# Optimization experiments

Measured on AMD Instinct MI355X. Metric: run time of the kernel, lower is better.

The kernel has to match this reference:

```python
import math
import jax, jax.numpy as jnp
from jax import lax
import numpy as np


D_MODEL = 2048
BATCH = 8
SEQ = 2048
DEPTH = 2

GRID_W = 64
CTX_LEN = 256
MIX_WIDTH = D_MODEL
ATT_WIDTH = MIX_WIDTH // 2
ATT_V_DIM = 128
ATT_QK_DIM = 64
ATT_HEADS = ATT_WIDTH // ATT_V_DIM
MLSTM_WIDTH = MIX_WIDTH - ATT_WIDTH
MLSTM_V_DIM = 256
MLSTM_QK_DIM = 128
MLSTM_HEADS = MLSTM_WIDTH // MLSTM_V_DIM
MLSTM_CHUNK = 64
CONV_WIDTH = 3
GATE_SOFTCAP = 15.0
ROPE_BASE = 10000.0
Q_BLOCK = 128
EPS = 1e-6

IN_SPLITS = (
    ATT_HEADS * 2 * ATT_QK_DIM,
    ATT_HEADS * 2 * ATT_QK_DIM,
    ATT_WIDTH,
    ATT_WIDTH,
    MLSTM_HEADS * MLSTM_QK_DIM,
    MLSTM_HEADS * MLSTM_QK_DIM,
    MLSTM_WIDTH,
    MLSTM_WIDTH,
    MLSTM_WIDTH,
    4 * MLSTM_HEADS,
)
IN_COLS = sum(IN_SPLITS)


def rms_norm(x, w):
    xf = x.astype(jnp.float32)
    y = xf * lax.rsqrt(jnp.mean(xf * xf, axis=-1, keepdims=True) + EPS)
    return (y * w.astype(jnp.float32)).astype(x.dtype)


def split_cols(p):
    idx = np.cumsum(IN_SPLITS)[:-1].tolist()
    return jnp.split(p, idx, axis=-1)


def axial_rope_tables(n_tokens):
    rows = n_tokens // GRID_W
    row = jnp.repeat(jnp.arange(rows), GRID_W).astype(jnp.float32)
    col = jnp.tile(jnp.arange(GRID_W), rows).astype(jnp.float32)
    n_freq = ATT_QK_DIM // 4
    inv = ROPE_BASE ** (-jnp.arange(n_freq, dtype=jnp.float32) / n_freq)
    ang = jnp.concatenate([row[:, None] * inv, col[:, None] * inv], axis=-1)
    return jnp.cos(ang), jnp.sin(ang)


def apply_rope(x, cos, sin):
    xf = x.astype(jnp.float32)
    x1, x2 = xf[..., 0::2], xf[..., 1::2]
    c = cos[:, None, None, :]
    s = sin[:, None, None, :]
    out = jnp.stack([x1 * c - x2 * s, x1 * s + x2 * c], axis=-1).reshape(x.shape)
    return out.astype(x.dtype)


def diff_softmax_mix(q, k, v, lam):
    s = jnp.einsum('bqhcd,bkhcd->bhcqk', q, k).astype(jnp.float32) * (ATT_QK_DIM ** -0.5)
    p = jax.nn.softmax(s, axis=-1)
    a = p[:, :, 0] - lam * p[:, :, 1]
    return jnp.einsum('bhqk,bkhe->bqhe', a.astype(v.dtype), v)


def diff_attention_branch(lat, ctx, lam_q1, lam_k1, lam_q2, lam_k2, subln_w, layer_idx, need_ctx_out):
    q, k, v, g = lat
    qc, kc, vc, gc = ctx
    B, T = q.shape[:2]
    f32 = jnp.float32
    lam_init = 0.8 - 0.6 * math.exp(-0.3 * layer_idx)
    lam = (jnp.exp(jnp.sum(lam_q1.astype(f32) * lam_k1.astype(f32)))
           - jnp.exp(jnp.sum(lam_q2.astype(f32) * lam_k2.astype(f32))) + lam_init)
    qk_heads = lambda t: t.reshape(t.shape[0], t.shape[1], ATT_HEADS, 2, ATT_QK_DIM)
    v_heads = lambda t: t.reshape(t.shape[0], t.shape[1], ATT_HEADS, ATT_V_DIM)
    cos, sin = axial_rope_tables(T)
    q = apply_rope(qk_heads(q), cos, sin)
    k = apply_rope(qk_heads(k), cos, sin)
    kc, vc = qk_heads(kc), v_heads(vc)
    k_all = jnp.concatenate([kc, k], axis=1)
    v_all = jnp.concatenate([vc, v_heads(v)], axis=1)
    n_blocks = T // Q_BLOCK
    q_blocks = jnp.swapaxes(q.reshape(B, n_blocks, Q_BLOCK, ATT_HEADS, 2, ATT_QK_DIM), 0, 1)
    o = lax.map(lambda qb: diff_softmax_mix(qb, k_all, v_all, lam), q_blocks)
    o = jnp.swapaxes(o, 0, 1).reshape(B, T, ATT_HEADS, ATT_V_DIM)

    def finish(o, gate):
        o = rms_norm(o, subln_w) * (1.0 - lam_init)
        return o.reshape(o.shape[0], o.shape[1], ATT_WIDTH) * jax.nn.silu(gate)

    y = finish(o, g)
    yc = finish(diff_softmax_mix(qk_heads(qc), kc, vc, lam), gc) if need_ctx_out else None
    return y, yc


def short_conv(x, w, b):
    pad = CONV_WIDTH // 2
    T = x.shape[1]
    xp = jnp.pad(x, ((0, 0), (pad, pad), (0, 0)))
    y = b
    for j in range(CONV_WIDTH):
        y = y + w[j] * xp[:, j:j + T]
    return y


def mlstm_chunkwise(q, k, v, ig, lf, state):
    B, H, T, _ = q.shape
    dv = v.shape[-1]
    nc = T // MLSTM_CHUNK

    def chunks(t):
        return jnp.moveaxis(t.reshape(B, H, nc, MLSTM_CHUNK, *t.shape[3:]), 2, 0)

    tril = jnp.tril(jnp.ones((MLSTM_CHUNK, MLSTM_CHUNK), dtype=bool))

    def step(carry, xs):
        C, n, m = carry
        qc, kc, vc, ic, fc = xs
        b = jnp.cumsum(fc, axis=-1)
        logw = jnp.where(tril, b[..., :, None] - b[..., None, :] + ic[..., None, :], -jnp.inf)
        inter = b + m[..., None]
        m_row = jnp.maximum(inter, jnp.max(logw, axis=-1))
        w = jnp.exp(logw - m_row[..., None])
        s = jnp.einsum('bhld,bhsd->bhls', qc, kc) * w
        sc = jnp.exp(inter - m_row)
        numer = sc[..., None] * jnp.einsum('bhld,bhde->bhle', qc, C) + jnp.einsum('bhls,bhse->bhle', s, vc)
        denom = sc * jnp.einsum('bhld,bhd->bhl', qc, n) + jnp.sum(s, axis=-1)
        h = numer / jnp.maximum(jnp.abs(denom), jnp.exp(-m_row))[..., None]
        b_last = b[..., -1]
        g = b_last[..., None] - b + ic
        m_new = jnp.maximum(b_last + m, jnp.max(g, axis=-1))
        wk = jnp.exp(g - m_new[..., None])
        decay = jnp.exp(b_last + m - m_new)
        C_new = decay[..., None, None] * C + jnp.einsum('bhsd,bhse->bhde', wk[..., None] * kc, vc)
        n_new = decay[..., None] * n + jnp.einsum('bhs,bhsd->bhd', wk, kc)
        return (C_new, n_new, m_new), h

    state, h = lax.scan(step, state, (chunks(q), chunks(k), chunks(v), chunks(ig), chunks(lf)))
    h = jnp.moveaxis(h, 0, 2).reshape(B, H, T, dv)
    return h, state


def mlstm_branch(lat, ctx, conv_w, conv_b, i_bias, f_bias, head_norm_w, need_ctx_out):
    f32 = jnp.float32

    def prep(q, k, v, gates):
        qk = jax.nn.silu(short_conv(jnp.concatenate([q, k], axis=-1), conv_w, conv_b))
        q, k = jnp.split(qk, 2, axis=-1)
        B, T = q.shape[:2]
        heads = lambda t, d: t.reshape(B, T, MLSTM_HEADS, d).transpose(0, 2, 1, 3).astype(f32)
        q = heads(q, MLSTM_QK_DIM)
        k = heads(k, MLSTM_QK_DIM) * (MLSTM_QK_DIM ** -0.5)
        v = heads(v, MLSTM_V_DIM)
        gp = gates.astype(f32).reshape(B, T, 2, 2, MLSTM_HEADS)
        cap = lambda t: GATE_SOFTCAP * jnp.tanh(t / GATE_SOFTCAP)
        ig = cap(gp[:, :, 0] + i_bias.astype(f32))
        lf = jax.nn.log_sigmoid(cap(gp[:, :, 1] + f_bias.astype(f32)))
        return q, k, v, ig.transpose(2, 0, 3, 1), lf.transpose(2, 0, 3, 1)

    ql, kl, vl, igl, lfl = prep(lat[0], lat[1], lat[2], lat[5])
    qc, kc, vc, igc, lfc = prep(ctx[0], ctx[1], ctx[2], ctx[5])
    B = ql.shape[0]
    h_lat, h_ctx = [], []
    for d in range(2):
        flip = (lambda t: jnp.flip(t, axis=2)) if d == 1 else (lambda t: t)
        state0 = (jnp.zeros((B, MLSTM_HEADS, MLSTM_QK_DIM, MLSTM_V_DIM), f32),
                  jnp.zeros((B, MLSTM_HEADS, MLSTM_QK_DIM), f32),
                  jnp.zeros((B, MLSTM_HEADS), f32))
        hc, state = mlstm_chunkwise(flip(qc), flip(kc), flip(vc), flip(igc[d]), flip(lfc[d]), state0)
        hl, _ = mlstm_chunkwise(flip(ql), flip(kl), flip(vl), flip(igl[d]), flip(lfl[d]), state)
        h_lat.append(flip(hl))
        h_ctx.append(flip(hc))

    def finish(h, o, g):
        Bh, H, T, dv = h.shape
        h = rms_norm(h.transpose(0, 2, 1, 3), head_norm_w.reshape(H, dv)).reshape(Bh, T, H * dv)
        return h.astype(o.dtype) * jax.nn.sigmoid(o) * jax.nn.silu(g)

    y = finish(h_lat[0] + h_lat[1], lat[3], lat[4])
    yc = finish(h_ctx[0] + h_ctx[1], ctx[3], ctx[4]) if need_ctx_out else None
    return y, yc


def hybrid_layer(x, xc, mod, mod_c, w_in, w_out, norm_pre, norm_post,
                 lam_q1, lam_k1, lam_q2, lam_k2, attn_subln,
                 conv_w, conv_b, i_bias, f_bias, mlstm_norm, layer_idx, need_ctx_out):
    shift, scale, gate = jnp.split(mod, 3, axis=-1)
    shift_c, scale_c, gate_c = jnp.split(mod_c, 3, axis=-1)
    h = rms_norm(x, norm_pre) * (1.0 + scale[:, None]) + shift[:, None]
    hc = rms_norm(xc, norm_pre) * (1.0 + scale_c) + shift_c
    pl = split_cols(h @ w_in)
    pc = split_cols(hc @ w_in)
    ya, yac = diff_attention_branch(pl[:4], pc[:4], lam_q1, lam_k1, lam_q2, lam_k2,
                                    attn_subln, layer_idx, need_ctx_out)
    ym, ymc = mlstm_branch(pl[4:], pc[4:], conv_w, conv_b, i_bias, f_bias, mlstm_norm, need_ctx_out)
    y = jnp.concatenate([ya, ym], axis=-1) @ w_out
    x = x + gate[:, None] * rms_norm(y, norm_post)
    if need_ctx_out:
        yc = jnp.concatenate([yac, ymc], axis=-1) @ w_out
        xc = xc + gate_c * rms_norm(yc, norm_post)
    return x, xc


def setup_inputs(seed: int = 0) -> dict:
    key = jax.random.key(seed)
    ks = jax.random.split(key, 20)
    f32 = jnp.float32
    nrm = lambda k, shape: jax.random.normal(k, shape, dtype=f32)
    return {
        'x': nrm(ks[0], (BATCH, SEQ, D_MODEL)),
        'c': nrm(ks[1], (BATCH, D_MODEL)),
        'ctx': nrm(ks[2], (BATCH, CTX_LEN, D_MODEL)),
        'c_ctx': nrm(ks[3], (D_MODEL,)),
        'w_ada': nrm(ks[4], (DEPTH, D_MODEL, 3 * D_MODEL)) * (0.5 * D_MODEL ** -0.5),
        'b_ada': nrm(ks[5], (DEPTH, 3 * D_MODEL)) * 0.02,
        'norm_pre': 1.0 + 0.05 * nrm(ks[6], (DEPTH, D_MODEL)),
        'norm_post': 1.0 + 0.05 * nrm(ks[7], (DEPTH, D_MODEL)),
        'w_in': nrm(ks[8], (DEPTH, D_MODEL, IN_COLS)) * (D_MODEL ** -0.5),
        'w_out': nrm(ks[9], (DEPTH, MIX_WIDTH, D_MODEL)) * (MIX_WIDTH ** -0.5),
        'lam_q1': 0.1 * nrm(ks[10], (DEPTH, ATT_QK_DIM)),
        'lam_k1': 0.1 * nrm(ks[11], (DEPTH, ATT_QK_DIM)),
        'lam_q2': 0.1 * nrm(ks[12], (DEPTH, ATT_QK_DIM)),
        'lam_k2': 0.1 * nrm(ks[13], (DEPTH, ATT_QK_DIM)),
        'attn_subln': 1.0 + 0.05 * nrm(ks[14], (DEPTH, ATT_V_DIM)),
        'conv_w': nrm(ks[15], (DEPTH, CONV_WIDTH, 2 * MLSTM_HEADS * MLSTM_QK_DIM)) * (CONV_WIDTH ** -0.5),
        'conv_b': 0.02 * nrm(ks[16], (DEPTH, 2 * MLSTM_HEADS * MLSTM_QK_DIM)),
        'i_bias': 0.1 * nrm(ks[17], (DEPTH, 2, MLSTM_HEADS)),
        'f_bias': jnp.linspace(3.0, 6.0, MLSTM_HEADS, dtype=f32) + 0.1 * nrm(ks[18], (DEPTH, 2, MLSTM_HEADS)),
        'mlstm_norm': 1.0 + 0.05 * nrm(ks[19], (DEPTH, MLSTM_WIDTH)),
    }


def reference(x, c, ctx, c_ctx, w_ada, b_ada, norm_pre, norm_post, w_in, w_out,
              lam_q1, lam_k1, lam_q2, lam_k2, attn_subln, conv_w, conv_b,
              i_bias, f_bias, mlstm_norm):
    xc = ctx
    sc = jax.nn.silu(c)
    sc_ctx = jax.nn.silu(c_ctx)
    for l in range(DEPTH):
        mod = sc @ w_ada[l] + b_ada[l]
        mod_c = sc_ctx @ w_ada[l] + b_ada[l]
        x, xc = hybrid_layer(x, xc, mod, mod_c, w_in[l], w_out[l], norm_pre[l], norm_post[l],
                             lam_q1[l], lam_k1[l], lam_q2[l], lam_k2[l], attn_subln[l],
                             conv_w[l], conv_b[l], i_bias[l], f_bias[l], mlstm_norm[l],
                             l, l < DEPTH - 1)
    return x
```

## Files before the change

kernel.hip:

```cpp
#include <hip/hip_runtime.h>
#include <hip/hip_cooperative_groups.h>
#include <stdint.h>
#include <math.h>

#define DEVI __device__ __forceinline__
typedef unsigned short bf16_t;

constexpr int DM = 2048, NBATCH = 8, SEQ = 2048, CTXL = 256;
constexpr int NLAT = NBATCH * SEQ, NCTX = NBATCH * CTXL, NTOK = NLAT + NCTX;
constexpr int INC = 8208, NP = 8192, MODW = 6144;
constexpr int C_QA = 0, C_KA = 1024, C_VA = 2048, C_GA = 3072, C_QB = 4096, C_KB = 4608, C_VB = 5120, C_OB = 6144, C_GB = 7168;
constexpr float EPS = 1e-6f;
constexpr int LDS_PHASE_BYTES = 155648;

constexpr size_t MiB = (size_t)1 << 20;
constexpr size_t WS_CTL = 0, WS_MOD = 1 * MiB, WS_SC = WS_MOD + 512 * 1024, WS_ROPE = 2 * MiB, WS_GATES = 3 * MiB, WS_WOUT = 8 * MiB,
                 WS_WIN = 24 * MiB, WS_XC = 56 * MiB, WS_H = 72 * MiB, WS_HM = 144 * MiB, WS_P = 216 * MiB, WS_END = 504 * MiB;

DEVI int opaque_tid() { int t = threadIdx.x; asm volatile("" : "+v"(t)); return t; }
DEVI float bf2f(bf16_t v) { return __uint_as_float(((unsigned)v) << 16); }
DEVI bf16_t f2bf(float f) { unsigned u = __float_as_uint(f); return (bf16_t)((u + 0x7fffu + ((u >> 16) & 1u)) >> 16); }
DEVI unsigned pk2(float lo, float hi) { return (unsigned)f2bf(lo) | ((unsigned)f2bf(hi) << 16); }
DEVI float wave_sum(float v) {
#pragma unroll
    for (int o = 32; o > 0; o >>= 1) v += __shfl_xor(v, o);
    return v;
}
DEVI float wave_max(float v) {
#pragma unroll
    for (int o = 32; o > 0; o >>= 1) v = fmaxf(v, __shfl_xor(v, o));
    return v;
}
DEVI float silu_f(float x) { return x / (1.f + expf(-x)); }
DEVI float sigmoid_f(float x) { return 1.f / (1.f + expf(-x)); }


DEVI void transpose_item(const float* __restrict__ W, int ldw, int K, int N, bf16_t* __restrict__ WT, float* scr, int item, int lane) {
    const int nblk = N / 32, kb = item / nblk, nb = item % nblk, k0 = 64 * kb, n0 = 32 * nb;
    float tv[32];
#pragma unroll
    for (int i = 0; i < 32; ++i) tv[i] = W[(size_t)(k0 + 2 * i + (lane >> 5)) * ldw + n0 + (lane & 31)];
#pragma unroll
    for (int i = 0; i < 32; ++i) scr[(2 * i + (lane >> 5)) * 33 + (lane & 31)] = tv[i];
    asm volatile("s_waitcnt lgkmcnt(0)" ::: "memory");
    const int c = lane & 7;
#pragma unroll
    for (int j = 0; j < 4; ++j) {
        const int n = (lane >> 3) + 8 * j; const float* s = scr + (8 * c) * 33 + n;
        uint4 o; o.x = pk2(s[0 * 33], s[1 * 33]); o.y = pk2(s[2 * 33], s[3 * 33]); o.z = pk2(s[4 * 33], s[5 * 33]); o.w = pk2(s[6 * 33], s[7 * 33]);
        *(uint4*)(WT + (size_t)(n0 + n) * K + k0 + 8 * c) = o;
    }
    asm volatile("s_waitcnt lgkmcnt(0)" ::: "memory");
}

namespace pg8 {
#define PG8_LAS __attribute__((address_space(3)))
typedef unsigned short bf16_t;
typedef short bf16x8 __attribute__((ext_vector_type(8)));
typedef float f32x4 __attribute__((ext_vector_type(4)));
typedef unsigned u32x4 __attribute__((ext_vector_type(4)));
constexpr int BM = 256, BK = 64, HALF = 128, HTB = HALF * BK * 2  , STAGE_BYTES = 8 * HTB, NXCD = 8, WGM = 8;

__host__ __device__ __forceinline__ int lds_byte(int r, int c) { const int st = (r >> 4) * 2 + (c >> 5), rr = r & 15, cc = c & 31, ob = rr * 64 + cc * 2; return st * 1024 + (ob ^ (((ob >> 9) & 1) << 5)); }
__host__ __device__ __forceinline__ void stage_rc(int b, int& R, int& C) { const int st = b / 1024, sb = b % 1024, swz = sb ^ (((sb >> 9) & 1) << 5); R = (st >> 1) * 16 + swz / 64; C = (st & 1) * 32 + (swz % 64) / 2; }
__host__ __device__ __forceinline__ int perm32(int rho) { const int n = rho >> 4, i = rho & 15; return 8 * (i >> 2) + 4 * n + (i & 3); }

struct Unit { int pm, pn; };
struct Gemm { const bf16_t* A; const bf16_t* Bt; int M, N, K; };

struct StaticOrder {
    int nM, nN, nwg, G, c;
    __host__ __device__ void init(int M, int N, int G_, int c_) { nM = M / BM; nN = N / BM; nwg = nM * nN; G = G_; c = c_; }
    __host__ __device__ bool next(int i, Unit& u) const {
        const long L = (long)i * G + c; if (L >= nwg) return false;
        int wgid = (int)L; { const int q = nwg / NXCD, r = nwg % NXCD, xcd = wgid % NXCD, off = wgid / NXCD; wgid = (xcd < r ? xcd * (q + 1) : r * (q + 1) + (xcd - r) * q) + off; }
        const int nig = WGM * nN, gid = wgid / nig, fm = gid * WGM, gsz = (nM - fm) < WGM ? (nM - fm) : WGM;
        u.pm = fm + ((wgid % nig) % gsz); u.pn = (wgid % nig) / gsz; return true;
    }
    __device__ __forceinline__ void a_ready(const Unit&) const {}
    __device__ __forceinline__ void done(const Unit&) const {}
};

__device__ __forceinline__ unsigned cvt_pk_bf16(float lo, float hi) { unsigned r; asm volatile("v_cvt_pk_bf16_f32 %0, %1, %2" : "=v"(r) : "v"(lo), "v"(hi)); return r; }

struct EpiBf16 {
    static constexpr bool PERM = true, AFTER_DRAIN = false;
    bf16_t* O; int ldc;
    __device__ __forceinline__ void operator()(const f32x4 (&acc)[2][2][4][2], const Unit& u, int wr, int wc, int fr, int fq) const {
        const int row0 = u.pm * BM + wr * 64 + fr, col0 = u.pn * BM + wc * 32 + 8 * fq;
#pragma unroll
        for (int ai = 0; ai < 2; ++ai)
#pragma unroll
            for (int m = 0; m < 4; ++m) { bf16_t* rowp = O + (size_t)(row0 + ai * HALF + m * 16) * ldc + col0;
#pragma unroll
                for (int bj = 0; bj < 2; ++bj) { const f32x4 v0 = acc[ai][bj][m][0], v1 = acc[ai][bj][m][1];
                    u32x4 w; w.x = cvt_pk_bf16(v0[0], v0[1]); w.y = cvt_pk_bf16(v0[2], v0[3]); w.z = cvt_pk_bf16(v1[0], v1[1]); w.w = cvt_pk_bf16(v1[2], v1[3]);
                    *(u32x4*)(rowp + bj * HALF) = w; } }
    }
};
struct EpiInProj {
    static constexpr bool PERM = true, AFTER_DRAIN = false;
    bf16_t* O; int ldc; const float* rope;
    __device__ __forceinline__ void operator()(const f32x4 (&acc)[2][2][4][2], const Unit& u, int wr, int wc, int fr, int fq) const {
        const int row0 = u.pm * BM + wr * 64 + fr, col0 = u.pn * BM + wc * 32 + 8 * fq;
        const bool do_rope = (u.pn < 8) && (u.pm < 64);
        const float qsc = (u.pn < 4) ? 0.18033688011112042f : 1.f;
#pragma unroll
        for (int ai = 0; ai < 2; ++ai)
#pragma unroll
            for (int m = 0; m < 4; ++m) { const int row = row0 + ai * HALF + m * 16; bf16_t* rowp = O + (size_t)row * ldc + col0;
                f32x4 cs01 = {1.f, 0.f, 1.f, 0.f}, cs23 = {1.f, 0.f, 1.f, 0.f};
                if (do_rope) { const int pos = (wc & 1) ? (row & 63) : ((row >> 6) & 31); const f32x4* rp = (const f32x4*)(rope + (size_t)(pos * 16 + 4 * fq) * 2); cs01 = rp[0]; cs23 = rp[1]; }
#pragma unroll
                for (int bj = 0; bj < 2; ++bj) { f32x4 v0 = acc[ai][bj][m][0], v1 = acc[ai][bj][m][1];
                    if (do_rope) {
                        const float a0 = v0[0] * cs01[0] - v0[1] * cs01[1], a1 = v0[0] * cs01[1] + v0[1] * cs01[0];
                        const float a2 = v0[2] * cs01[2] - v0[3] * cs01[3], a3 = v0[2] * cs01[3] + v0[3] * cs01[2];
                        const float b0 = v1[0] * cs23[0] - v1[1] * cs23[1], b1 = v1[0] * cs23[1] + v1[1] * cs23[0];
                        const float b2 = v1[2] * cs23[2] - v1[3] * cs23[3], b3 = v1[2] * cs23[3] + v1[3] * cs23[2];
                        v0 = (f32x4){a0, a1, a2, a3}; v1 = (f32x4){b0, b1, b2, b3};
                    }
                    v0 = v0 * qsc; v1 = v1 * qsc;
                    u32x4 w; w.x = cvt_pk_bf16(v0[0], v0[1]); w.y = cvt_pk_bf16(v0[2], v0[3]); w.z = cvt_pk_bf16(v1[0], v1[1]); w.w = cvt_pk_bf16(v1[2], v1[3]);
                    *(u32x4*)(rowp + bj * HALF) = w; } }
    }
};

template <class Epi, class Sched, bool ALIGN_EPI = false, bool SP2 = false>
__device__ __forceinline__ void gemm_phase(PG8_LAS unsigned char* lds, const Gemm g, const Sched& S, const Epi& E) {
    const int tid = opaque_tid(), wid = __builtin_amdgcn_readfirstlane(tid >> 6), lane = tid & 63, wr = wid >> 2, wc = wid & 3, fr = lane & 15, fq = lane >> 4;
    const int K = g.K, nt = K / BK;
    unsigned voffA[2], voffB[2];
#pragma unroll
    for (int i = 0; i < 2; ++i) { int R, C; stage_rc(tid * 16 + i * 8192, R, C); const int Rb = Epi::PERM ? ((R & ~31) + perm32(R & 31)) : R;
        voffA[i] = (unsigned)(R * K + C) * 2u; voffB[i] = (unsigned)(Rb * K + C) * 2u; }
    const size_t kstep = (size_t)(BK * 2);
    const size_t hstep = (size_t)HALF * K * 2;
    const size_t tstep = 2 * hstep;
    const unsigned ldsw = (unsigned)wid * 1024u;
    const int aoff = lds_byte(wr * 64 + fr, fq * 8), boff = lds_byte(wc * 32 + fr, fq * 8);
#define PG8_SA(b, h) (((b) * 2 + (h)) * HTB)
#define PG8_SB(b, h) ((4 + (b) * 2 + (h)) * HTB)
#define PG8_STAGE(bufoff, gbase, voff) do { _Pragma("unroll") for (int _i = 0; _i < 2; ++_i) \
        __builtin_amdgcn_global_load_lds((const unsigned*)((const char*)(gbase) + (voff)[_i]), (PG8_LAS unsigned*)(lds + (bufoff) + ldsw + _i * 8192), 16, 0, 0); } while (0)
#define PG8_LDA(dst, b, h) do { _Pragma("unroll") for (int m = 0; m < 4; ++m) _Pragma("unroll") for (int k = 0; k < 2; ++k) dst[m][k] = *(const PG8_LAS bf16x8*)(lds + PG8_SA(b, h) + aoff + m * 2048 + k * 1024); } while (0)
#define PG8_LDB(dst, b, h) do { _Pragma("unroll") for (int n = 0; n < 2; ++n) _Pragma("unroll") for (int k = 0; k < 2; ++k) dst[n][k] = *(const PG8_LAS bf16x8*)(lds + PG8_SB(b, h) + boff + n * 2048 + k * 1024); } while (0)
#define PG8_MMA(ai, bj, At, Bt) do { __builtin_amdgcn_s_setprio(1); _Pragma("unroll") for (int m = 0; m < 4; ++m) _Pragma("unroll") for (int n = 0; n < 2; ++n) _Pragma("unroll") for (int k = 0; k < 2; ++k) \
        acc[ai][bj][m][n] = __builtin_amdgcn_mfma_f32_16x16x32_bf16(Bt[n][k], At[m][k], acc[ai][bj][m][n], 0, 0, 0); __builtin_amdgcn_s_setprio(0); } while (0)
#define PG8_WAIT_V(n) asm volatile("s_waitcnt vmcnt(" #n ")" ::: "memory")
#define PG8_WAIT_L(n) asm volatile("s_waitcnt lgkmcnt(" #n ")" ::: "memory")
#define PG8_BAR __builtin_amdgcn_s_barrier()
#define PG8_SCHED __builtin_amdgcn_sched_barrier(0)
    Unit cur, nxt; int ui = 0;
    if (!S.next(0, cur)) return;
    f32x4 acc[2][2][4][2];
#pragma unroll
    for (int a = 0; a < 2; ++a)
#pragma unroll
        for (int b = 0; b < 2; ++b)
#pragma unroll
            for (int m = 0; m < 4; ++m)
#pragma unroll
                for (int n = 0; n < 2; ++n) acc[a][b][m][n] = (f32x4){0.f, 0.f, 0.f, 0.f};
    bf16x8 At[4][2], B0[2][2], B1[2][2];
    const char* cA = (const char*)g.A + (size_t)cur.pm * tstep; const char* cB = (const char*)g.Bt + (size_t)cur.pn * tstep;
    S.a_ready(cur);
    if constexpr (SP2) {
        PG8_STAGE(PG8_SB(0, 0), cB, voffB); PG8_STAGE(PG8_SB(0, 1), cB + hstep, voffB); PG8_STAGE(PG8_SA(0, 0), cA, voffA); PG8_STAGE(PG8_SA(0, 1), cA + hstep, voffA);
        if (wr == 1) PG8_BAR;
        PG8_WAIT_V(2); PG8_BAR;
        PG8_STAGE(PG8_SB(1, 0), cB + kstep, voffB); PG8_STAGE(PG8_SA(1, 0), cA + kstep, voffA); PG8_STAGE(PG8_SB(1, 1), cB + hstep + kstep, voffB);
        PG8_WAIT_V(6); PG8_BAR;
    } else {
        PG8_STAGE(PG8_SB(0, 0), cB, voffB); PG8_STAGE(PG8_SA(0, 0), cA, voffA); PG8_STAGE(PG8_SB(0, 1), cB + hstep, voffB); PG8_STAGE(PG8_SA(0, 1), cA + hstep, voffA);
        if (wr == 1) PG8_BAR;
        PG8_WAIT_V(4); PG8_BAR;
        PG8_STAGE(PG8_SB(1, 0), cB + kstep, voffB); PG8_STAGE(PG8_SA(1, 0), cA + kstep, voffA); PG8_STAGE(PG8_SB(1, 1), cB + hstep + kstep, voffB);
        PG8_WAIT_V(6); PG8_BAR;
    }
    for (;;) {
        const bool has_next = S.next(ui + 1, nxt);
        const char* nA = has_next ? (const char*)g.A + (size_t)nxt.pm * tstep : cA; const char* nB = has_next ? (const char*)g.Bt + (size_t)nxt.pn * tstep : cB;
        for (int t = 0; t < nt; t += 2) {
            const bool last = (t == nt - 2);
            const char* a1 = cA + (size_t)(t + 1) * kstep;
            const char* a2 = last ? nA : cA + (size_t)(t + 2) * kstep; const char* b2 = last ? nB : cB + (size_t)(t + 2) * kstep;
            const char* a3 = a2 + kstep; const char* b3 = b2 + kstep;
            if (last && has_next) S.a_ready(nxt);
            if constexpr (SP2) {
            PG8_LDB(B0, 0, 0); PG8_LDB(B1, 0, 1); PG8_SCHED; PG8_LDA(At, 0, 0); PG8_STAGE(PG8_SA(1, 1), a1 + hstep, voffA);
            PG8_WAIT_V(8); PG8_WAIT_L(0); PG8_BAR; PG8_MMA(0, 0, At, B0); PG8_MMA(0, 1, At, B1); PG8_BAR; PG8_SCHED;
            PG8_LDA(At, 0, 1); PG8_STAGE(PG8_SB(0, 0), b2, voffB); PG8_STAGE(PG8_SB(0, 1), b2 + hstep, voffB); PG8_STAGE(PG8_SA(0, 0), a2, voffA);
            PG8_WAIT_V(8); PG8_WAIT_L(0); PG8_BAR; PG8_MMA(1, 0, At, B0); PG8_MMA(1, 1, At, B1); PG8_BAR; PG8_SCHED;
            PG8_LDB(B0, 1, 0); PG8_LDB(B1, 1, 1); PG8_SCHED; PG8_LDA(At, 1, 0); PG8_STAGE(PG8_SA(0, 1), a2 + hstep, voffA);
            PG8_WAIT_V(8); PG8_WAIT_L(0); PG8_BAR; PG8_MMA(0, 0, At, B0); PG8_MMA(0, 1, At, B1); PG8_BAR; PG8_SCHED;
            PG8_LDA(At, 1, 1); PG8_STAGE(PG8_SB(1, 0), b3, voffB); PG8_STAGE(PG8_SB(1, 1), b3 + hstep, voffB); PG8_STAGE(PG8_SA(1, 0), a3, voffA);
            PG8_WAIT_V(8); PG8_WAIT_L(0); PG8_BAR; PG8_MMA(1, 0, At, B0); PG8_MMA(1, 1, At, B1); PG8_BAR; PG8_SCHED;
            } else {
            PG8_LDB(B0, 0, 0); PG8_SCHED; PG8_LDA(At, 0, 0); PG8_STAGE(PG8_SA(1, 1), a1 + hstep, voffA);
            PG8_WAIT_L(8); PG8_BAR; PG8_WAIT_L(0); PG8_MMA(0, 0, At, B0); PG8_BAR; PG8_SCHED;
            PG8_LDB(B1, 0, 1); PG8_STAGE(PG8_SB(0, 0), b2, voffB);
            PG8_BAR; PG8_WAIT_L(0); PG8_MMA(0, 1, At, B1); PG8_BAR;
            PG8_LDA(At, 0, 1); PG8_STAGE(PG8_SA(0, 0), a2, voffA);
            PG8_BAR; PG8_WAIT_L(0); PG8_MMA(1, 0, At, B0); PG8_BAR; PG8_SCHED;
            PG8_STAGE(PG8_SB(0, 1), b2 + hstep, voffB);
            PG8_WAIT_V(6); PG8_BAR; PG8_MMA(1, 1, At, B1); PG8_BAR;
            PG8_LDB(B0, 1, 0); PG8_SCHED; PG8_LDA(At, 1, 0); PG8_STAGE(PG8_SA(0, 1), a2 + hstep, voffA);
            PG8_WAIT_L(8); PG8_BAR; PG8_WAIT_L(0); PG8_MMA(0, 0, At, B0); PG8_BAR; PG8_SCHED;
            PG8_LDB(B1, 1, 1); PG8_STAGE(PG8_SB(1, 0), b3, voffB);
            PG8_BAR; PG8_WAIT_L(0); PG8_MMA(0, 1, At, B1); PG8_BAR;
            PG8_LDA(At, 1, 1); PG8_STAGE(PG8_SA(1, 0), a3, voffA);
            PG8_BAR; PG8_WAIT_L(0); PG8_MMA(1, 0, At, B0); PG8_BAR; PG8_SCHED;
            PG8_STAGE(PG8_SB(1, 1), b3 + hstep, voffB);
            PG8_WAIT_V(6); PG8_BAR; PG8_MMA(1, 1, At, B1); PG8_BAR;
            }
        }
        if constexpr (ALIGN_EPI) { if (wr == 0) PG8_BAR; }
        if constexpr (!Epi::AFTER_DRAIN) { E(acc, cur, wr, wc, fr, fq); S.done(cur); }
        if (!has_next) break;
#pragma unroll
        for (int a = 0; a < 2; ++a)
#pragma unroll
            for (int b = 0; b < 2; ++b)
#pragma unroll
                for (int m = 0; m < 4; ++m)
#pragma unroll
                    for (int n = 0; n < 2; ++n) acc[a][b][m][n] = (f32x4){0.f, 0.f, 0.f, 0.f};
        cur = nxt; cA = nA; cB = nB; ++ui;
        if constexpr (ALIGN_EPI) { if (wr == 1) PG8_BAR; }
    }
    PG8_WAIT_V(0);
    if constexpr (!ALIGN_EPI) { if (wr == 0) PG8_BAR; }
    PG8_BAR;
    if constexpr (Epi::AFTER_DRAIN) { E.fused(acc, cur, wr, wc, fr, fq, lds, wid, lane); S.done(cur); }
#undef PG8_SA
#undef PG8_SB
#undef PG8_STAGE
#undef PG8_LDA
#undef PG8_LDB
#undef PG8_MMA
#undef PG8_WAIT_V
#undef PG8_WAIT_L
#undef PG8_BAR
#undef PG8_SCHED
}
}

namespace att {
using bf16x8 = __attribute__((ext_vector_type(8))) short;
using s16x4  = __attribute__((ext_vector_type(4))) short;
using f32x16 = __attribute__((ext_vector_type(16))) float;
using u32x4  = __attribute__((ext_vector_type(4))) unsigned;
constexpr int NW = 8, QBLK = 32, KVBLK = 64, QROWS = 128;
constexpr float SCALE = 0.125f, QPRESCALE = SCALE * 1.4426950408889634f, THRL = 8.f;
constexpr int SHM_V = KVBLK * 128 * 2, SHM_K = KVBLK * 128 * 2, SHM_ATTN = 2 * SHM_V + 2 * SHM_K + NW * 64 * 4;
#define KSWZ(row, colB) ((row) * 256 + ((colB) ^ (((row) & 7) << 4)))
#define SBAR() __builtin_amdgcn_sched_barrier(0)
__device__ __forceinline__ int crow(int r, int hi) { return (r & 3) + 8 * (r >> 2) + 4 * hi; }
__device__ __forceinline__ unsigned cvtpk(float lo, float hi) { unsigned r; asm volatile("v_cvt_pk_bf16_f32 %0, %1, %2" : "=v"(r) : "v"(lo), "v"(hi)); return r; }
__device__ __forceinline__ void partialSM(f32x16& p0, f32x16& p1, float& mhat, f32x16& negm, float& alpha) {
  float a = fmaxf(fmaxf(p0[0], p0[1]), p1[0]), b2 = fmaxf(fmaxf(p0[2], p0[3]), p1[1]); a = fmaxf(fmaxf(a, p1[2]), p1[3]);
#pragma unroll
  for (int r = 4; r < 16; r += 4) { a = fmaxf(fmaxf(a, p0[r]), p0[r + 1]); b2 = fmaxf(fmaxf(b2, p0[r + 2]), p0[r + 3]); a = fmaxf(fmaxf(a, p1[r]), p1[r + 1]); b2 = fmaxf(fmaxf(b2, p1[r + 2]), p1[r + 3]); }
  float rm = fmaxf(a, b2);
  { auto rr = __builtin_amdgcn_permlane32_swap(__float_as_uint(rm), __float_as_uint(rm), false, false);
    rm = fmaxf(__uint_as_float(rr[0]), __uint_as_float(rr[1])); }
  alpha = 1.f;
  if (__builtin_expect(__any(rm > THRL), 0)) {
    const float dl = fmaxf(rm, 0.f); mhat += dl;
#pragma unroll
    for (int r = 0; r < 16; ++r) { p0[r] -= dl; p1[r] -= dl; }
#pragma unroll
    for (int r = 0; r < 16; ++r) negm[r] = -mhat;
    alpha = __builtin_amdgcn_exp2f(-dl);
  }
#pragma unroll
  for (int r = 0; r < 16; ++r) p0[r] = __builtin_amdgcn_exp2f(p0[r]);
}
__device__ __forceinline__ void finishSM(f32x16& p0, f32x16& p1, float alpha, float& l_reg, bf16x8& pa0, bf16x8& pa1, bf16x8& pa2, bf16x8& pa3) {
#pragma unroll
  for (int r = 0; r < 16; ++r) p1[r] = __builtin_amdgcn_exp2f(p1[r]);
  float ps = 0;
#pragma unroll
  for (int r = 0; r < 16; ++r) ps += p0[r];
#pragma unroll
  for (int r = 0; r < 16; ++r) ps += p1[r];
  { auto rr = __builtin_amdgcn_permlane32_swap(__float_as_uint(ps), __float_as_uint(ps), false, false);
    ps = __uint_as_float(rr[0]) + __uint_as_float(rr[1]); }
  l_reg = l_reg * alpha + ps;
#define PK4(P, BASE, OUT) do { unsigned a0 = cvtpk(P[BASE + 0], P[BASE + 1]), a1 = cvtpk(P[BASE + 2], P[BASE + 3]);   \
    unsigned b0 = cvtpk(P[BASE + 4], P[BASE + 5]), b1 = cvtpk(P[BASE + 6], P[BASE + 7]);                              \
    auto r0 = __builtin_amdgcn_permlane32_swap(a0, b0, false, false); auto r1 = __builtin_amdgcn_permlane32_swap(a1, b1, false, false); \
    u32x4 w = {r0[0], r1[0], r0[1], r1[1]}; OUT = *reinterpret_cast<bf16x8*>(&w); } while (0)
  PK4(p0, 0, pa0); PK4(p0, 8, pa1); PK4(p1, 0, pa2); PK4(p1, 8, pa3);
#undef PK4
}
__device__ __forceinline__ void qkt(f32x16& p0, f32x16& p1, const char* Ks, const bf16x8* qr, const f32x16& negm, int r32, int hi, int sub) {
#pragma unroll
  for (int d0 = 0; d0 < 4; ++d0) { const int cb = (sub * 64 + d0 * 16 + hi * 8) * 2;
    const bf16x8 b0 = *reinterpret_cast<const bf16x8*>(Ks + KSWZ(r32, cb));
    const bf16x8 b1 = *reinterpret_cast<const bf16x8*>(Ks + KSWZ(32 + r32, cb));
    if (d0 == 0) { p0 = __builtin_amdgcn_mfma_f32_32x32x16_bf16(b0, qr[0], negm, 0, 0, 0); p1 = __builtin_amdgcn_mfma_f32_32x32x16_bf16(b1, qr[0], negm, 0, 0, 0); }
    else { p0 = __builtin_amdgcn_mfma_f32_32x32x16_bf16(b0, qr[d0], p0, 0, 0, 0); p1 = __builtin_amdgcn_mfma_f32_32x32x16_bf16(b1, qr[d0], p1, 0, 0, 0); } }
}
__device__ __forceinline__ int v_st(int k, int c) { const int kk = (k & ~0xC) | ((k & 4) << 1) | ((k & 8) >> 1); return ((kk >> 3) * 4 + (c >> 5)) * 512 + ((kk & 7) * 32 + (c & 31)) * 2; }
__device__ __forceinline__ int v_rd_base(int lane) { return ((lane & 3) << 3) | (((lane >> 2) & 3) << 6) | (((lane >> 4) & 1) << 5) | (((lane >> 5) & 1) << 8); }
constexpr int v_rd_off(int d0, int ks, int half) { return d0 * 512 + ks * 4096 + half * 2048; }
template <int OFF> __device__ __forceinline__ s16x4 tr_read(int vb) {
  s16x4 r; asm volatile("ds_read_b64_tr_b16 %0, %1 offset:%2" : "=&v"(r) : "v"(vb), "i"(OFF) : "memory"); return r;
}
template <int D0> __device__ __forceinline__ void pv_one(f32x16& od, int vb, bf16x8 pa0, bf16x8 pa1, bf16x8 pa2, bf16x8 pa3) {
  const s16x4 l0 = tr_read<v_rd_off(D0, 0, 0)>(vb), h0 = tr_read<v_rd_off(D0, 0, 1)>(vb), l1 = tr_read<v_rd_off(D0, 1, 0)>(vb), h1 = tr_read<v_rd_off(D0, 1, 1)>(vb);
  const s16x4 l2 = tr_read<v_rd_off(D0, 2, 0)>(vb), h2 = tr_read<v_rd_off(D0, 2, 1)>(vb), l3 = tr_read<v_rd_off(D0, 3, 0)>(vb), h3 = tr_read<v_rd_off(D0, 3, 1)>(vb);
  asm volatile("s_waitcnt lgkmcnt(0)" ::: "memory"); SBAR();
#define PK(L, H) (bf16x8){L[0], L[1], L[2], L[3], H[0], H[1], H[2], H[3]}
  od = __builtin_amdgcn_mfma_f32_32x32x16_bf16(pa0, PK(l0, h0), od, 0, 0, 0);
  od = __builtin_amdgcn_mfma_f32_32x32x16_bf16(pa1, PK(l1, h1), od, 0, 0, 0);
  od = __builtin_amdgcn_mfma_f32_32x32x16_bf16(pa2, PK(l2, h2), od, 0, 0, 0);
  od = __builtin_amdgcn_mfma_f32_32x32x16_bf16(pa3, PK(l3, h3), od, 0, 0, 0);
#undef PK
}
__device__ __forceinline__ void pv_d0(f32x16* o, int vb, bf16x8 pa0, bf16x8 pa1, bf16x8 pa2, bf16x8 pa3) {
  pv_one<0>(o[0], vb, pa0, pa1, pa2, pa3); pv_one<1>(o[1], vb, pa0, pa1, pa2, pa3); pv_one<2>(o[2], vb, pa0, pa1, pa2, pa3); pv_one<3>(o[3], vb, pa0, pa1, pa2, pa3);
}
__device__ __forceinline__ long ktile_row(int b, int t) { return t < 4 ? (long)(NLAT + b * CTXL + 64 * t) : (long)(b * SEQ + 64 * (t - 4)); }

__device__ __forceinline__ void attn_unit(const bf16_t* __restrict__ Pm, bf16_t* __restrict__ Y, long qrow0, int b, int hh, int NT, float lam, float lam_init,
                                          const float* __restrict__ subln, char* lds) {
  const int tid = opaque_tid(), wid = tid >> 6, lane = tid & 63, r32 = lane & 31, hi = lane >> 5;
  const int sub = wid & 1, pr = wid >> 1;
  char* V_lds = lds; char* K_lds = lds + 2 * SHM_V;
  float* ws = (float*)(lds + 2 * SHM_V + 2 * SHM_K) + wid * 64; float* li_l = ws; float* al_l = ws + 32;
  float mhat = 0.f, l_reg = 0; f32x16 o[4] = {}; f32x16 negm = {}; bf16x8 qr[4];
  const bf16_t* Qw = Pm + (qrow0 + pr * QBLK + r32) * NP + C_QA + hh * 128 + sub * 64 + hi * 8;
#pragma unroll
  for (int d0 = 0; d0 < 4; ++d0) qr[d0] = *reinterpret_cast<const bf16x8*>(Qw + d0 * 16);
  const int sr = tid >> 4, sc = (tid & 15) * 8, vst0 = v_st(sr, sc), vst1 = v_st(32 + sr, sc);
  const int vb0 = (int)(uintptr_t)V_lds + v_rd_base(lane);
  const bf16_t* Kcol = Pm + C_KA + hh * 128 + sc; const bf16_t* Vcol = Pm + C_VA + hh * 128 + sc;
  struct { bf16x8 vs0, vs1, ks0, ks1; } sr_[1];
#define SLOAD(i, t) do { const long r0_ = ktile_row(b, (t)) + sr; \
    sr_[i].vs0 = *reinterpret_cast<const bf16x8*>(Vcol + r0_ * NP); sr_[i].vs1 = *reinterpret_cast<const bf16x8*>(Vcol + (r0_ + 32) * NP); \
    sr_[i].ks0 = *reinterpret_cast<const bf16x8*>(Kcol + r0_ * NP); sr_[i].ks1 = *reinterpret_cast<const bf16x8*>(Kcol + (r0_ + 32) * NP); } while (0)
#define SWRITE(bb, i) do { *(bf16x8*)(V_lds + (bb) * SHM_V + vst0) = sr_[i].vs0; *(bf16x8*)(V_lds + (bb) * SHM_V + vst1) = sr_[i].vs1; const int kc = sc * 2; \
    *(bf16x8*)(K_lds + (bb) * SHM_K + KSWZ(sr, kc)) = sr_[i].ks0; *(bf16x8*)(K_lds + (bb) * SHM_K + KSWZ(32 + sr, kc)) = sr_[i].ks1; } while (0)
#define SWAIT() asm volatile("s_waitcnt vmcnt(0)" ::: "memory")
#define RESC(a) do { if (__any((a) < 1.f)) { if (hi == 0) al_l[r32] = (a); asm volatile("s_waitcnt lgkmcnt(0)" ::: "memory"); \
    _Pragma("unroll") for (int d = 0; d < 4; ++d) _Pragma("unroll") for (int r = 0; r < 16; ++r) o[d][r] *= al_l[crow(r, hi)]; } } while (0)
  f32x16 pA0, pA1, pB0, pB1; float alA, alB; bf16x8 pa0, pa1, pa2, pa3;
  constexpr int SE = 0, SO = 0;
  SLOAD(SE, 0); asm volatile("s_waitcnt vmcnt(0)" ::: "memory"); SWRITE(0, SE); __syncthreads();
  qkt(pA0, pA1, K_lds, qr, negm, r32, hi, sub); partialSM(pA0, pA1, mhat, negm, alA);
  SLOAD(SO, 1);
  SWAIT(); SWRITE(1, SO); __syncthreads();
  for (int j = 1; j + 1 < NT; j += 2) {
    SBAR(); qkt(pB0, pB1, K_lds + SHM_K, qr, negm, r32, hi, sub);
    finishSM(pA0, pA1, alA, l_reg, pa0, pa1, pa2, pa3); SBAR();
    SLOAD(SO, j + 1); SBAR();
    pv_d0(o, vb0, pa0, pa1, pa2, pa3); partialSM(pB0, pB1, mhat, negm, alB);
    __syncthreads(); SWAIT(); SWRITE(0, SE);
    RESC(alB); __syncthreads();
    SBAR(); qkt(pA0, pA1, K_lds, qr, negm, r32, hi, sub);
    finishSM(pB0, pB1, alB, l_reg, pa0, pa1, pa2, pa3); SBAR();
    SLOAD(SE, j + 2); SBAR();
    pv_d0(o, vb0 + SHM_V, pa0, pa1, pa2, pa3); partialSM(pA0, pA1, mhat, negm, alA);
    __syncthreads(); SWAIT(); SWRITE(1, SO);
    RESC(alA); __syncthreads();
  }
  SBAR(); qkt(pB0, pB1, K_lds + SHM_K, qr, negm, r32, hi, sub);
  finishSM(pA0, pA1, alA, l_reg, pa0, pa1, pa2, pa3); SBAR();
  pv_d0(o, vb0, pa0, pa1, pa2, pa3); partialSM(pB0, pB1, mhat, negm, alB);
  __syncthreads(); RESC(alB);
  finishSM(pB0, pB1, alB, l_reg, pa0, pa1, pa2, pa3); SBAR();
  pv_d0(o, vb0 + SHM_V, pa0, pa1, pa2, pa3);
  if (hi == 0) li_l[r32] = l_reg; asm volatile("s_waitcnt lgkmcnt(0)" ::: "memory");
  const float fac = sub ? lam : 1.f;
#pragma unroll
  for (int r = 0; r < 16; ++r) { const float rl = fac * __builtin_amdgcn_rcpf(li_l[crow(r, hi)]);
#pragma unroll
    for (int d0 = 0; d0 < 4; ++d0) o[d0][r] *= rl; }
  __syncthreads();
  float* XB = (float*)lds + pr * 4096;
  if (sub == 1) {
#pragma unroll
    for (int d0 = 0; d0 < 4; ++d0)
#pragma unroll
      for (int r = 0; r < 16; ++r) XB[(d0 * 16 + r) * 64 + lane] = o[d0][r];
  }
  __syncthreads();
  if (sub == 0) {
    float ss[16];
#pragma unroll
    for (int r = 0; r < 16; ++r) { float a = 0.f;
#pragma unroll
      for (int d0 = 0; d0 < 4; ++d0) { o[d0][r] -= XB[(d0 * 16 + r) * 64 + lane]; a += o[d0][r] * o[d0][r]; }
      ss[r] = a; }
#pragma unroll
    for (int r = 0; r < 16; ++r) {
#pragma unroll
      for (int off = 1; off < 32; off <<= 1) ss[r] += __shfl_xor(ss[r], off);
      ss[r] = rsqrtf(ss[r] * (1.f / 128.f) + EPS) * (1.f - lam_init);
    }
    float sw[4];
#pragma unroll
    for (int d0 = 0; d0 < 4; ++d0) sw[d0] = subln[d0 * 32 + r32];
#pragma unroll
    for (int r = 0; r < 16; ++r) { const long row = qrow0 + pr * QBLK + crow(r, hi);
      const bf16_t* gp = Pm + row * NP + C_GA + hh * 128 + r32; bf16_t* yp = Y + row * DM + hh * 128 + r32;
#pragma unroll
      for (int d0 = 0; d0 < 4; ++d0) { const float g = bf2f(gp[d0 * 32]); yp[d0 * 32] = f2bf(o[d0][r] * ss[r] * sw[d0] * (g / (1.f + __expf(-g)))); } }
  }
  __syncthreads();
#undef SLOAD
#undef SWRITE
#undef SWAIT
#undef RESC
}
__device__ __forceinline__ void attn_phase(const bf16_t* __restrict__ Pm, bf16_t* __restrict__ Y, const float* lq1, const float* lk1, const float* lq2, const float* lk2,
                                           const float* __restrict__ subln, float lam_init, bool ctx_out, unsigned* qcnt  ,
                                           volatile __attribute__((address_space(3))) unsigned* bcast, char* lds) {
  const int tid = opaque_tid(), lane = tid & 63;
  const float lam = expf(wave_sum(lq1[lane] * lk1[lane])) - expf(wave_sum(lq2[lane] * lk2[lane])) + lam_init;
  const int G = gridDim.x, bx = blockIdx.x; const int vcu = (G % 8 == 0) ? (bx % 8) * (G / 8) + bx / 8 : bx;
  const int g0 = (G == 256) ? (vcu >> 5) : (bx & 7);
  const int nun = 128 + (ctx_out ? 16 : 0);
  for (int gi = 0; gi < 8; ++gi) {
    const int g = (g0 + gi) & 7;
    for (;;) {
      if (tid == 0) bcast[0] = __hip_atomic_fetch_add(qcnt + 64 * g, 1u, __ATOMIC_RELAXED, __HIP_MEMORY_SCOPE_AGENT);
      __syncthreads();
      const int u = (int)bcast[0];
      __syncthreads();
      if (u >= nun) break;
      if (u < 128) { const int bh = g * 8 + (u >> 4), qb = u & 15, b = bh >> 3, hh = bh & 7; attn_unit(Pm, Y, (long)b * SEQ + qb * QROWS, b, hh, 36, lam, lam_init, subln, lds); }
      else { const int v = u - 128, bh = g * 8 + (v >> 1), qb = v & 1, b = bh >> 3, hh = bh & 7; attn_unit(Pm, Y, (long)NLAT + b * CTXL + qb * QROWS, b, hh, 4, lam, lam_init, subln, lds); }
    }
  }
}
#undef KSWZ
#undef SBAR
}

namespace mls {
using bf16x8 = __attribute__((ext_vector_type(8))) short;
using s16x4  = __attribute__((ext_vector_type(4))) short;
using f32x4  = __attribute__((ext_vector_type(4))) float;
constexpr int QSTRB = 272, SSTRB = 144;
constexpr int VSTRB = 528;
constexpr int L_Q = 0, L_K = L_Q + 64 * QSTRB, L_V = L_K + 64 * QSTRB, L_S = L_V + 64 * VSTRB, L_CT = L_S + 64 * SSTRB, L_SM = L_CT + 256 * QSTRB, L_END = L_SM + 8192;
static_assert(L_END <= LDS_PHASE_BYTES && (L_K % 16) == 0 && (L_V % 16) == 0 && (L_S % 16) == 0 && (L_CT % 16) == 0 && (L_SM % 16) == 0, "mlstm LDS map");
__device__ __forceinline__ f32x4 mfma16(bf16x8 a, bf16x8 b, f32x4 c) { return __builtin_amdgcn_mfma_f32_16x16x32_bf16(a, b, c, 0, 0, 0); }
struct TrPair { s16x4 lo, hi; };
__device__ __forceinline__ TrPair tr_issue(unsigned addr, int rsb) {
  TrPair t;
  asm volatile("ds_read_b64_tr_b16 %0, %1" : "=&v"(t.lo) : "v"(addr) : "memory");
  asm volatile("ds_read_b64_tr_b16 %0, %1" : "=&v"(t.hi) : "v"(addr + 4u * (unsigned)rsb) : "memory");
  return t;
}
__device__ __forceinline__ bf16x8 tr_pack(const TrPair& t) { return (bf16x8){t.lo[0], t.lo[1], t.lo[2], t.lo[3], t.hi[0], t.hi[1], t.hi[2], t.hi[3]}; }
#define TR_PIN(t) asm volatile("" : "+v"((t).lo), "+v"((t).hi))
__device__ __forceinline__ float wave_scan_incl(float v) {
  v += __builtin_bit_cast(float, __builtin_amdgcn_update_dpp(0, __builtin_bit_cast(int, v), 0x111, 0xF, 0xF, false));
  v += __builtin_bit_cast(float, __builtin_amdgcn_update_dpp(0, __builtin_bit_cast(int, v), 0x112, 0xF, 0xF, false));
  v += __builtin_bit_cast(float, __builtin_amdgcn_update_dpp(0, __builtin_bit_cast(int, v), 0x114, 0xF, 0xF, false));
  v += __builtin_bit_cast(float, __builtin_amdgcn_update_dpp(0, __builtin_bit_cast(int, v), 0x118, 0xF, 0xF, false));
  v += __builtin_bit_cast(float, __builtin_amdgcn_update_dpp(0, __builtin_bit_cast(int, v), 0x142, 0xA, 0xF, false));
  v += __builtin_bit_cast(float, __builtin_amdgcn_update_dpp(0, __builtin_bit_cast(int, v), 0x143, 0xC, 0xF, false));
  return v;
}
__device__ __forceinline__ float fast_tanh(float x) { return 1.f - 2.f * __builtin_amdgcn_rcpf(1.f + __expf(2.f * x)); }

__device__ __forceinline__ void tr_v4(unsigned base, TrPair& a0, TrPair& a1, TrPair& b0, TrPair& b1, TrPair& c0, TrPair& c1, TrPair& d0, TrPair& d1) {
  asm volatile(
    "ds_read_b64_tr_b16 %0, %16\n\tds_read_b64_tr_b16 %1, %16 offset:2112\n\tds_read_b64_tr_b16 %2, %16 offset:16896\n\tds_read_b64_tr_b16 %3, %16 offset:19008\n\t"
    "ds_read_b64_tr_b16 %4, %16 offset:32\n\tds_read_b64_tr_b16 %5, %16 offset:2144\n\tds_read_b64_tr_b16 %6, %16 offset:16928\n\tds_read_b64_tr_b16 %7, %16 offset:19040\n\t"
    "ds_read_b64_tr_b16 %8, %16 offset:64\n\tds_read_b64_tr_b16 %9, %16 offset:2176\n\tds_read_b64_tr_b16 %10, %16 offset:16960\n\tds_read_b64_tr_b16 %11, %16 offset:19072\n\t"
    "ds_read_b64_tr_b16 %12, %16 offset:96\n\tds_read_b64_tr_b16 %13, %16 offset:2208\n\tds_read_b64_tr_b16 %14, %16 offset:16992\n\tds_read_b64_tr_b16 %15, %16 offset:19104\n\t"
    "s_waitcnt lgkmcnt(0)"
    : "=&v"(a0.lo), "=&v"(a0.hi), "=&v"(a1.lo), "=&v"(a1.hi), "=&v"(b0.lo), "=&v"(b0.hi), "=&v"(b1.lo), "=&v"(b1.hi),
      "=&v"(c0.lo), "=&v"(c0.hi), "=&v"(c1.lo), "=&v"(c1.hi), "=&v"(d0.lo), "=&v"(d0.hi), "=&v"(d1.lo), "=&v"(d1.hi)
    : "v"(base) : "memory");
}
__device__ __forceinline__ bf16x8 scale_frag(const TrPair& t, const float4 wa, const float4 wb) {
  const float f0 = bf2f((bf16_t)t.lo[0]) * wa.x, f1 = bf2f((bf16_t)t.lo[1]) * wa.y, f2 = bf2f((bf16_t)t.lo[2]) * wa.z, f3 = bf2f((bf16_t)t.lo[3]) * wa.w;
  const float f4 = bf2f((bf16_t)t.hi[0]) * wb.x, f5 = bf2f((bf16_t)t.hi[1]) * wb.y, f6 = bf2f((bf16_t)t.hi[2]) * wb.z, f7 = bf2f((bf16_t)t.hi[3]) * wb.w;
  return __builtin_bit_cast(bf16x8, make_uint4(pk2(f0, f1), pk2(f2, f3), pk2(f4, f5), pk2(f6, f7)));
}

__device__ __forceinline__ void mlstm_unit(const bf16_t* __restrict__ Pm, const bf16_t* __restrict__ QKC  , const float* __restrict__ GATES,
                                           bf16_t* __restrict__ HM, const float* __restrict__ i_bias, const float* __restrict__ f_bias,
                                           int b, int head, int dir, bool ctx_out, char* lds) {
  const int tid = opaque_tid(), wid = __builtin_amdgcn_readfirstlane(tid >> 6), lane = tid & 63, lr = lane & 15, kg = lane >> 4;
  char* q_lds = lds + L_Q; char* k_lds = lds + L_K; char* v_lds = lds + L_V; char* s_lds = lds + L_S; char* ct_lds = lds + L_CT;
  float* bl = (float*)(lds + L_SM); float* bsp = bl + 64; float* av = bsp + 64; float* wkl = av + 64; float* qn = wkl + 64; float* nvec = qn + 64; float* rs = nvec + 128; float* npart = rs + 1024;
  const unsigned lds0 = (unsigned)(uintptr_t)lds;
  const unsigned trq = (unsigned)((8 * kg + (lr >> 2)) * QSTRB + (4 * (lr & 3)) * 2), trv = (unsigned)((8 * kg + (lr >> 2)) * VSTRB + (4 * (lr & 3)) * 2);
  if (tid < 128) nvec[tid] = 0.f;
  const float ibias = i_bias[dir * 4 + head], fbias = f_bias[dir * 4 + head];
  const int chg = tid & 31, rg = tid >> 5; const bool isk = chg >= 16;
  const int qkcol = 1024 + (isk ? 512 : 0) + head * 128 + (chg & 15) * 8;
  const int vrow = tid >> 3, vch = tid & 7;
  uint4 pq0, pq1, pq2, pq3, pv0, pv1, pv2, pv3; float pgi, pgf;
#define MLS_LOAD(c_) do { const int c__ = (c_); const bool ic_ = c__ < 4; const int T_ = ic_ ? CTXL : SEQ, cc_ = ic_ ? c__ : c__ - 4; \
    const long rb_ = ic_ ? (long)(NLAT + b * CTXL) : (long)b * SEQ; const int t0_ = dir ? (T_ - 64 * (cc_ + 1)) : 64 * cc_; \
    { const bf16_t* qp_ = QKC + (rb_ + t0_ + rg) * DM + qkcol; pq0 = *(const uint4*)qp_; pq1 = *(const uint4*)(qp_ + 16 * DM); pq2 = *(const uint4*)(qp_ + 32 * DM); pq3 = *(const uint4*)(qp_ + 48 * DM); } \
    { const uint4* vp_ = (const uint4*)(Pm + (rb_ + t0_ + vrow) * NP + C_VB + head * 256 + vch * 32); pv0 = vp_[0]; pv1 = vp_[1]; pv2 = vp_[2]; pv3 = vp_[3]; } \
    const float* gr_ = GATES + (rb_ + t0_ + (dir ? 63 - lane : lane)) * 16; pgi = gr_[dir * 4 + head]; pgf = gr_[8 + dir * 4 + head]; } while (0)
  MLS_LOAD(0);
  f32x4 Cacc[16];
#pragma unroll
  for (int e = 0; e < 16; ++e) Cacc[e] = (f32x4){0.f, 0.f, 0.f, 0.f};
  float gprev = 0.f;
  __syncthreads();
  for (int c = 0; c < 36; ++c) {
    const bool isctx = c < 4; const int T = isctx ? CTXL : SEQ, cc = isctx ? c : c - 4;
    const long rowbase = isctx ? (long)(NLAT + b * CTXL) : (long)b * SEQ;
    const int t0 = dir ? (T - 64 * (cc + 1)) : 64 * cc;
    const bool need_h = ctx_out || !isctx;
    float gamma, wk_l;
    {
      const float igv = 15.f * fast_tanh((pgi + ibias) * (1.f / 15.f));
      const float fc = 15.f * fast_tanh((pgf + fbias) * (1.f / 15.f));
      const float lfv = fminf(fc, 0.f) - __logf(1.f + __expf(-fabsf(fc)));
      const float bcum = wave_scan_incl(lfv);
      const float b63 = __builtin_bit_cast(float, __builtin_amdgcn_readlane(__builtin_bit_cast(int, bcum), 63));
      gamma = __expf(b63); wk_l = __expf(b63 - bcum + igv);
      if (wid == 0) { bl[lane] = bcum; bsp[lane] = bcum - igv; av[lane] = __expf(bcum); wkl[lane] = wk_l; }
      if (c > 0 && tid < 128) nvec[tid] = gprev * nvec[tid] + (npart[tid] + npart[128 + tid]) + (npart[256 + tid] + npart[384 + tid]);
    }
#pragma unroll
    for (int eblk = 0; eblk < 16; ++eblk) { uint2 w_; w_.x = pk2(Cacc[eblk][0], Cacc[eblk][1]); w_.y = pk2(Cacc[eblk][2], Cacc[eblk][3]);
      *(uint2*)(ct_lds + (eblk * 16 + lr) * QSTRB + (wid * 16 + 4 * kg) * 2) = w_; }
    { char* dst = (isk ? k_lds : q_lds) + (chg & 15) * 16;
      *(uint4*)(dst + (dir ? 63 - rg : rg) * QSTRB) = pq0; *(uint4*)(dst + (dir ? 47 - rg : rg + 16) * QSTRB) = pq1;
      *(uint4*)(dst + (dir ? 31 - rg : rg + 32) * QSTRB) = pq2; *(uint4*)(dst + (dir ? 15 - rg : rg + 48) * QSTRB) = pq3; }
    { char* dst = v_lds + (dir ? 63 - vrow : vrow) * VSTRB + vch * 64;
      *(uint4*)dst = pv0; *(uint4*)(dst + 16) = pv1; *(uint4*)(dst + 32) = pv2; *(uint4*)(dst + 48) = pv3; }
    if (c + 1 < 36) MLS_LOAD(c + 1);
    __syncthreads();
    if (need_h) {
      const int lblk = wid >> 1;
#pragma unroll
      for (int u2 = 0; u2 < 2; ++u2) {
        const int sblk = 2 * (wid & 1) + u2;
        if (sblk <= lblk) {
          f32x4 acc = {0.f, 0.f, 0.f, 0.f};
#pragma unroll
          for (int ks = 0; ks < 4; ++ks) {
            const bf16x8 ka = *(const bf16x8*)(k_lds + (sblk * 16 + lr) * QSTRB + (ks * 32 + 8 * kg) * 2);
            const bf16x8 qb = *(const bf16x8*)(q_lds + (lblk * 16 + lr) * QSTRB + (ks * 32 + 8 * kg) * 2);
            acc = mfma16(ka, qb, acc);
          }
          const int l = lblk * 16 + lr; const float blv = bl[l];
          float v4[4]; float sum = 0.f;
#pragma unroll
          for (int r = 0; r < 4; ++r) { const int sidx = sblk * 16 + 4 * kg + r; const float w = (sidx <= l) ? __expf(blv - bsp[sidx]) : 0.f; v4[r] = acc[r] * w; sum += v4[r]; }
          uint2 w; w.x = pk2(v4[0], v4[1]); w.y = pk2(v4[2], v4[3]);
          *(uint2*)(s_lds + l * SSTRB + (sblk * 16 + 4 * kg) * 2) = w;
          rs[(sblk * 4 + kg) * 64 + l] = sum;
        } else if ((lblk == 0 && sblk == 1) || (lblk == 2 && sblk == 3)) {
          *(uint2*)(s_lds + (lblk * 16 + lr) * SSTRB + (sblk * 16 + 4 * kg) * 2) = make_uint2(0u, 0u);
        }
      }
      { const int l = tid >> 3, part = tid & 7; float a = 0.f;
        const unsigned* qp = (const unsigned*)(q_lds + l * QSTRB + part * 32);
#pragma unroll
        for (int i = 0; i < 8; ++i) { const unsigned wd = qp[i]; a += __uint_as_float(wd << 16) * nvec[part * 16 + 2 * i] + __uint_as_float(wd & 0xffff0000u) * nvec[part * 16 + 2 * i + 1]; }
        a += __builtin_bit_cast(float, __builtin_amdgcn_update_dpp(0, __builtin_bit_cast(int, a), 0xB1, 0xF, 0xF, false));
        a += __builtin_bit_cast(float, __builtin_amdgcn_update_dpp(0, __builtin_bit_cast(int, a), 0x4E, 0xF, 0xF, false));
        a += __builtin_bit_cast(float, __builtin_amdgcn_update_dpp(0, __builtin_bit_cast(int, a), 0x141, 0xF, 0xF, false));
        if (part == 0) qn[l] = a; }
    }
    __syncthreads();
    if (need_h) {
      const int lblk = wid >> 1, l = lblk * 16 + lr, eh = wid & 1;
      float d = av[l] * qn[l];
      for (int sb = 0; sb <= lblk; ++sb) d += (rs[(sb * 4 + 0) * 64 + l] + rs[(sb * 4 + 1) * 64 + l]) + (rs[(sb * 4 + 2) * 64 + l] + rs[(sb * 4 + 3) * 64 + l]);
      const float a_l = av[l], dinv = 1.f / fmaxf(fabsf(d), 1.f);
      bf16x8 qb[4];
#pragma unroll
      for (int ks = 0; ks < 4; ++ks) qb[ks] = *(const bf16x8*)(q_lds + l * QSTRB + (ks * 32 + 8 * kg) * 2);
      const bf16x8 sb0 = *(const bf16x8*)(s_lds + l * SSTRB + (8 * kg) * 2);
      bf16x8 sb1 = sb0; if (lblk >= 2) sb1 = *(const bf16x8*)(s_lds + l * SSTRB + (32 + 8 * kg) * 2);
      const int t = dir ? (t0 + 63 - l) : (t0 + l);
      bf16_t* hp = HM + ((size_t)dir * NTOK + rowbase + t) * 1024 + head * 256 + eh * 128 + 4 * kg;
#pragma unroll
      for (int half = 0; half < 2; ++half) {
        TrPair a0, a1, b0, b1, c0, c1, d0, d1;
        tr_v4(lds0 + L_V + trv + (unsigned)((eh * 8 + half * 4) * 32), a0, a1, b0, b1, c0, c1, d0, d1);
        __builtin_amdgcn_sched_barrier(0);
#define MLS_HTILE(ti, VA0, VA1) do { const int eblk = eh * 8 + half * 4 + (ti); f32x4 acc1 = {0.f, 0.f, 0.f, 0.f}, acc2 = {0.f, 0.f, 0.f, 0.f}; \
          _Pragma("unroll") for (int ks = 0; ks < 4; ++ks) { const bf16x8 ca = *(const bf16x8*)(ct_lds + (eblk * 16 + lr) * QSTRB + (ks * 32 + 8 * kg) * 2); acc1 = mfma16(ca, qb[ks], acc1); } \
          acc2 = mfma16(tr_pack(VA0), sb0, acc2); if (lblk >= 2) acc2 = mfma16(tr_pack(VA1), sb1, acc2); \
          uint2 w_; w_.x = pk2((a_l * acc1[0] + acc2[0]) * dinv, (a_l * acc1[1] + acc2[1]) * dinv); w_.y = pk2((a_l * acc1[2] + acc2[2]) * dinv, (a_l * acc1[3] + acc2[3]) * dinv); \
          *(uint2*)(hp + (half * 4 + (ti)) * 16) = w_; } while (0)
        MLS_HTILE(0, a0, a1); MLS_HTILE(1, b0, b1); MLS_HTILE(2, c0, c1); MLS_HTILE(3, d0, d1);
#undef MLS_HTILE
      }
    }
    {
      bf16x8 kA0, kA1;
      { TrPair ka0, ka1; const unsigned ak = lds0 + L_K + trq + (unsigned)(wid * 32);
        asm volatile("ds_read_b64_tr_b16 %0, %4\n\tds_read_b64_tr_b16 %1, %4 offset:1088\n\tds_read_b64_tr_b16 %2, %4 offset:8704\n\tds_read_b64_tr_b16 %3, %4 offset:9792\n\ts_waitcnt lgkmcnt(0)"
                     : "=&v"(ka0.lo), "=&v"(ka0.hi), "=&v"(ka1.lo), "=&v"(ka1.hi) : "v"(ak) : "memory");
        const float4 w0 = *(const float4*)(wkl + 8 * kg), w1 = *(const float4*)(wkl + 8 * kg + 4), w2 = *(const float4*)(wkl + 32 + 8 * kg), w3 = *(const float4*)(wkl + 36 + 8 * kg);
        kA0 = scale_frag(ka0, w0, w1); kA1 = scale_frag(ka1, w2, w3); }
#pragma unroll
      for (int q4 = 0; q4 < 4; ++q4) {
        TrPair a0, a1, b0, b1, c0, c1, d0, d1;
        tr_v4(lds0 + L_V + trv + (unsigned)(q4 * 128), a0, a1, b0, b1, c0, c1, d0, d1);
        __builtin_amdgcn_sched_barrier(0);
#define MLS_CUPD(ti, V0, V1) do { f32x4 cc_ = Cacc[q4 * 4 + (ti)] * gamma; cc_ = mfma16(kA0, tr_pack(V0), cc_); cc_ = mfma16(kA1, tr_pack(V1), cc_); Cacc[q4 * 4 + (ti)] = cc_; } while (0)
        MLS_CUPD(0, a0, a1); MLS_CUPD(1, b0, b1); MLS_CUPD(2, c0, c1); MLS_CUPD(3, d0, d1);
#undef MLS_CUPD
      }
      { const int dd = tid & 127, sq = tid >> 7; float a = 0.f; const bf16_t* kp = (const bf16_t*)k_lds + (sq * 16) * (QSTRB / 2) + dd;
#pragma unroll
        for (int si = 0; si < 16; ++si) a += bf2f(kp[si * (QSTRB / 2)]) * wkl[sq * 16 + si];
        npart[sq * 128 + dd] = a; }
      gprev = gamma;
    }
    __syncthreads();
  }
#undef MLS_LOAD
}
__device__ __forceinline__ void qkconv_phase(const bf16_t* __restrict__ Pm, bf16_t* __restrict__ QKC, const float* __restrict__ conv_w, const float* __restrict__ conv_b) {
  const int tid = opaque_tid(), lane = tid & 63, wave = tid >> 6;
  const int gw = blockIdx.x * 8 + wave, ngw = gridDim.x * 8;
  const int half = gw & 1, c0 = half * 512 + lane * 8;
  float cw0[8], cw1[8], cw2[8], cbv[8];
#pragma unroll
  for (int i = 0; i < 8; ++i) { cw0[i] = conv_w[c0 + i]; cw1[i] = conv_w[1024 + c0 + i]; cw2[i] = conv_w[2048 + c0 + i]; cbv[i] = conv_b[c0 + i]; }
  const float osc = half ? 0.08838834764831845f : 1.f;
  for (int it = gw >> 1; it < NTOK / 8; it += ngw >> 1) {
    const int r0 = it * 8; const bool isl = r0 < NLAT; const int seq0 = isl ? (r0 / SEQ) * SEQ : NLAT + ((r0 - NLAT) / CTXL) * CTXL, T = isl ? SEQ : CTXL;
    uint4 x[10];
#pragma unroll
    for (int r = 0; r < 10; ++r) { const int t = r0 - seq0 - 1 + r; x[r] = (t >= 0 && t < T) ? *(const uint4*)(Pm + (size_t)(seq0 + t) * NP + C_QB + c0) : make_uint4(0u, 0u, 0u, 0u); }
#pragma unroll
    for (int r = 0; r < 8; ++r) {
      const unsigned a0[4] = {x[r].x, x[r].y, x[r].z, x[r].w}, a1[4] = {x[r + 1].x, x[r + 1].y, x[r + 1].z, x[r + 1].w}, a2[4] = {x[r + 2].x, x[r + 2].y, x[r + 2].z, x[r + 2].w};
      float o[8];
#pragma unroll
      for (int i = 0; i < 8; ++i) {
        const float v0 = (i & 1) ? __uint_as_float(a0[i >> 1] & 0xffff0000u) : __uint_as_float(a0[i >> 1] << 16);
        const float v1 = (i & 1) ? __uint_as_float(a1[i >> 1] & 0xffff0000u) : __uint_as_float(a1[i >> 1] << 16);
        const float v2 = (i & 1) ? __uint_as_float(a2[i >> 1] & 0xffff0000u) : __uint_as_float(a2[i >> 1] << 16);
        const float z = cbv[i] + cw0[i] * v0 + cw1[i] * v1 + cw2[i] * v2;
        o[i] = osc * z / (1.f + __expf(-z));
      }
      uint4 w; w.x = pk2(o[0], o[1]); w.y = pk2(o[2], o[3]); w.z = pk2(o[4], o[5]); w.w = pk2(o[6], o[7]);
      *(uint4*)(QKC + (size_t)(r0 + r) * DM + 1024 + c0) = w;
    }
  }
}
__device__ __forceinline__ void mlstm_phase(const bf16_t* __restrict__ Pm, const bf16_t* __restrict__ QKC, const float* __restrict__ GATES, bf16_t* __restrict__ HM,
                                            const float* __restrict__ i_bias, const float* __restrict__ f_bias, bool ctx_out, char* lds) {
  const int G = gridDim.x, bx = blockIdx.x;
  if (G == 256) { const int vcu = (bx % 8) * 32 + bx / 8; if ((vcu & 31) < 8) { const int u = (vcu >> 5) * 8 + (vcu & 31); mlstm_unit(Pm, QKC, GATES, HM, i_bias, f_bias, u >> 3, (u >> 1) & 3, u & 1, ctx_out, lds); } }
  else for (int u = bx; u < 64; u += G) mlstm_unit(Pm, QKC, GATES, HM, i_bias, f_bias, u >> 3, (u >> 1) & 3, u & 1, ctx_out, lds);
}
}

DEVI void mod_unit(int unit, const float* __restrict__ c, const float* __restrict__ c_ctx, const float* __restrict__ w_ada, const float* __restrict__ b_ada, float* __restrict__ MOD, float* ldsf) {
    const int tid = opaque_tid(), ci = tid & 63, kgp = tid >> 6;
    const int l = unit / 96, cb = unit % 96;
    float* sc = ldsf; float* red = ldsf + 9 * DM;
    for (int i = tid; i < 9 * DM; i += 512) { const float v = (i < 8 * DM) ? c[i] : c_ctx[i - 8 * DM]; sc[i] = silu_f(v); }
    __syncthreads();
    float acc[9];
#pragma unroll
    for (int r = 0; r < 9; ++r) acc[r] = 0.f;
    const float* w = w_ada + (size_t)l * DM * MODW + cb * 64 + ci;
#pragma unroll 32
    for (int k = kgp * 256; k < kgp * 256 + 256; ++k) {
        const float wv = w[(size_t)k * MODW];
#pragma unroll
        for (int r = 0; r < 9; ++r) acc[r] += sc[r * DM + k] * wv;
    }
#pragma unroll
    for (int r = 0; r < 9; ++r) red[(kgp * 9 + r) * 64 + ci] = acc[r];
    __syncthreads();
    for (int idx = tid; idx < 9 * 64; idx += 512) {
        const int r = idx >> 6, cc = idx & 63; float s = 0.f;
#pragma unroll
        for (int g = 0; g < 8; ++g) s += red[(g * 9 + r) * 64 + cc];
        MOD[(size_t)(l * 9 + r) * MODW + cb * 64 + cc] = s + b_ada[l * MODW + cb * 64 + cc];
    }
    __syncthreads();
}
DEVI void transpose_items(const float* __restrict__ W, int ldw, int K, int N, bf16_t* __restrict__ WT, float* scr, int gw, int ngw, int lane) {
    const int nitems = (K / 64) * (N / 32);
    for (int it = gw; it < nitems; it += ngw) transpose_item(W, ldw, K, N, WT, scr, it, lane);
}
DEVI void finish_row(const bf16_t* __restrict__ P, const bf16_t* __restrict__ HM, const float* __restrict__ mnorm, bf16_t* __restrict__ Y, int row, int lane) {
#pragma unroll
    for (int head = 0; head < 4; ++head) {
        const int col = head * 256 + 4 * lane;
        const uint2 a = *(const uint2*)(HM + (size_t)row * 1024 + col), c = *(const uint2*)(HM + ((size_t)NTOK + row) * 1024 + col);
        float h[4];
        h[0] = __uint_as_float(a.x << 16) + __uint_as_float(c.x << 16); h[1] = __uint_as_float(a.x & 0xffff0000u) + __uint_as_float(c.x & 0xffff0000u);
        h[2] = __uint_as_float(a.y << 16) + __uint_as_float(c.y << 16); h[3] = __uint_as_float(a.y & 0xffff0000u) + __uint_as_float(c.y & 0xffff0000u);
        const float ss = wave_sum(h[0] * h[0] + h[1] * h[1] + h[2] * h[2] + h[3] * h[3]);
        const float r = rsqrtf(ss * (1.f / 256.f) + EPS);
        const uint2 ov = *(const uint2*)(P + (size_t)row * NP + C_OB + col), gv = *(const uint2*)(P + (size_t)row * NP + C_GB + col);
        const float o[4] = {__uint_as_float(ov.x << 16), __uint_as_float(ov.x & 0xffff0000u), __uint_as_float(ov.y << 16), __uint_as_float(ov.y & 0xffff0000u)};
        const float g[4] = {__uint_as_float(gv.x << 16), __uint_as_float(gv.x & 0xffff0000u), __uint_as_float(gv.y << 16), __uint_as_float(gv.y & 0xffff0000u)};
        const float4 w = *(const float4*)(mnorm + col);
        const float wv[4] = {w.x, w.y, w.z, w.w};
        float y[4];
#pragma unroll
        for (int e = 0; e < 4; ++e) y[e] = h[e] * r * wv[e] * sigmoid_f(o[e]) * silu_f(g[e]);
        uint2 out; out.x = pk2(y[0], y[1]); out.y = pk2(y[2], y[3]);
        *(uint2*)(Y + (size_t)row * DM + 1024 + col) = out;
    }
}
DEVI void load_row(const float* __restrict__ xr, float4 (&v)[8], int lane) {
#pragma unroll
    for (int j = 0; j < 8; ++j) v[j] = ((const float4*)xr)[lane + 64 * j];
}
DEVI void post_regs(float4 (&v)[8], const bf16_t* __restrict__ y2row, const float* __restrict__ gate, const float* __restrict__ npost, float* __restrict__ orow, int lane) {
    uint2 yv[8]; float ss = 0.f;
#pragma unroll
    for (int j = 0; j < 8; ++j) {
        yv[j] = *(const uint2*)(y2row + 4 * (lane + 64 * j));
        const float y0 = __uint_as_float(yv[j].x << 16), y1 = __uint_as_float(yv[j].x & 0xffff0000u), y2 = __uint_as_float(yv[j].y << 16), y3 = __uint_as_float(yv[j].y & 0xffff0000u);
        ss += y0 * y0 + y1 * y1 + y2 * y2 + y3 * y3;
    }
    ss = wave_sum(ss);
    const float rstd = rsqrtf(ss * (1.f / DM) + EPS);
#pragma unroll
    for (int j = 0; j < 8; ++j) {
        const int k0 = 4 * (lane + 64 * j);
        const float4 gt = *(const float4*)(gate + k0), w = *(const float4*)(npost + k0);
        const float y0 = __uint_as_float(yv[j].x << 16), y1 = __uint_as_float(yv[j].x & 0xffff0000u), y2 = __uint_as_float(yv[j].y << 16), y3 = __uint_as_float(yv[j].y & 0xffff0000u);
        v[j].x += gt.x * (y0 * rstd * w.x); v[j].y += gt.y * (y1 * rstd * w.y); v[j].z += gt.z * (y2 * rstd * w.z); v[j].w += gt.w * (y3 * rstd * w.w);
        *(float4*)(orow + k0) = v[j];
        asm volatile("" ::: "memory");
    }
}
DEVI void norm_regs(const float4 (&v)[8], const float* __restrict__ shift, const float* __restrict__ scale, const float* __restrict__ npre, bf16_t* __restrict__ hrow, char* trow, int lane) {
    float ss = 0.f;
#pragma unroll
    for (int j = 0; j < 8; ++j) ss += v[j].x * v[j].x + v[j].y * v[j].y + v[j].z * v[j].z + v[j].w * v[j].w;
    ss = wave_sum(ss);
    const float rstd = rsqrtf(ss * (1.f / DM) + EPS);
#pragma unroll
    for (int j = 0; j < 8; ++j) {
        const int k0 = 4 * (lane + 64 * j);
        const float4 w = *(const float4*)(npre + k0), sh = *(const float4*)(shift + k0), sc = *(const float4*)(scale + k0);
        uint2 o;
        o.x = pk2(v[j].x * rstd * w.x * (1.f + sc.x) + sh.x, v[j].y * rstd * w.y * (1.f + sc.y) + sh.y);
        o.y = pk2(v[j].z * rstd * w.z * (1.f + sc.z) + sh.z, v[j].w * rstd * w.w * (1.f + sc.w) + sh.w);
        *(uint2*)(hrow + k0) = o; *(uint2*)(trow + k0 * 2) = o;
        asm volatile("" ::: "memory");
    }
}
constexpr int NT_ROWB = (DM + 8) * 2;
template <bool POST>
DEVI void norm_phase(const float* __restrict__ xlat, const float* __restrict__ xctx, const bf16_t* __restrict__ Y2, const float* __restrict__ mod_post, const float* __restrict__ npost,
                     float* olat, float* octx, const float* __restrict__ mod_n, const float* __restrict__ npre, const float* __restrict__ wg, bf16_t* __restrict__ H,
                     float* __restrict__ GATES, char* lds) {
    typedef short bf16x8 __attribute__((ext_vector_type(8))); typedef float f32x4 __attribute__((ext_vector_type(4)));
    const int tid = opaque_tid(), lane = tid & 63, wave = tid >> 6, lr = lane & 15, kgp = lane >> 4;
    char* tile = lds; float* red = (float*)(lds + 8 * NT_ROWB);
    bf16x8 bfrag[8];
    {
        const float* wp = wg + (size_t)(wave * 256 + 8 * kgp) * INC + lr;
#pragma unroll
        for (int ks = 0; ks < 8; ++ks) {
            unsigned w4[4];
#pragma unroll
            for (int q = 0; q < 4; ++q) { w4[q] = pk2(wp[0], wp[INC]); wp += 2 * INC; asm volatile("" : "+v"(wp)); }
            wp += (size_t)24 * INC; asm volatile("" : "+v"(wp));
            bfrag[ks] = __builtin_bit_cast(bf16x8, make_uint4(w4[0], w4[1], w4[2], w4[3]));
        }
    }
    for (int grp = blockIdx.x; grp < NTOK / 8; grp += gridDim.x) {
        const int row = grp * 8 + wave; const bool isl = row < NLAT; const int b = isl ? row / SEQ : 8;
        {
            float4 v[8];
            load_row(isl ? xlat + (size_t)row * DM : xctx + (size_t)(row - NLAT) * DM, v, lane);
            if (POST) post_regs(v, Y2 + (size_t)row * DM, mod_post + (size_t)b * MODW + 2 * DM, npost, isl ? olat + (size_t)row * DM : octx + (size_t)(row - NLAT) * DM, lane);
            norm_regs(v, mod_n + (size_t)b * MODW, mod_n + (size_t)b * MODW + DM, npre, H + (size_t)row * DM, tile + wave * NT_ROWB, lane);
        }
        __syncthreads();
        f32x4 acc = {0.f, 0.f, 0.f, 0.f};
#pragma unroll
        for (int ks = 0; ks < 8; ++ks) {
            bf16x8 af = {0, 0, 0, 0, 0, 0, 0, 0};
            if (lr < 8) af = *(const bf16x8*)(tile + lr * NT_ROWB + (wave * 256 + ks * 32 + 8 * kgp) * 2);
            acc = __builtin_amdgcn_mfma_f32_16x16x32_bf16(af, bfrag[ks], acc, 0, 0, 0);
        }
        if (kgp < 2) {
#pragma unroll
            for (int r = 0; r < 4; ++r) red[(wave * 8 + 4 * kgp + r) * 16 + lr] = acc[r];
        }
        __syncthreads();
        if (tid < 128) { const int rr = tid >> 4, cc = tid & 15; float sum = 0.f;
#pragma unroll
            for (int w8 = 0; w8 < 8; ++w8) sum += red[(w8 * 8 + rr) * 16 + cc];
            GATES[(size_t)(grp * 8 + rr) * 16 + cc] = sum; }
    }
    __syncthreads();
}

#define XB_TMO      128
#define XB_XCNT(j)  (256  + 64 * (j))
#define XB_XSUB(j)  (1280 + 64 * (j))
#define XB_XGEN(j)  (2304 + 64 * (j))
#define XB_TOP      3328
#define XB_TOPGEN   3392
#define XCD_BAR_WORDS 3456
#define XB_SPIN_CAP (1u << 18)

__device__ __forceinline__ unsigned xb_ld(unsigned* p)              { return __hip_atomic_load(p, __ATOMIC_RELAXED, __HIP_MEMORY_SCOPE_AGENT); }
__device__ __forceinline__ unsigned xb_add(unsigned* p, unsigned v) { return __hip_atomic_fetch_add(p, v, __ATOMIC_RELAXED, __HIP_MEMORY_SCOPE_AGENT); }
__device__ __forceinline__ unsigned xb_xcc_id() { return (unsigned)__builtin_amdgcn_s_getreg((3 << 11) | 20) & 0xFu; }
#define XB_SPIN(cond, bar) do { unsigned _sp = 0; while (cond) { __builtin_amdgcn_s_sleep(1); \
    if ((++_sp & 255u) == 0u) { if (xb_ld(&(bar)[XB_TMO])) break; if (_sp > XB_SPIN_CAP) { atomicAdd(&(bar)[XB_TMO], 1u); break; } } } } while (0)

struct XcdBarrier {
    unsigned* bar; unsigned x;
    volatile __attribute__((address_space(3))) unsigned* st;
};

__device__ __forceinline__ XcdBarrier xcd_barrier_post(unsigned* bar, volatile __attribute__((address_space(3))) unsigned* st) {
    XcdBarrier b; b.bar = bar; b.x = xb_xcc_id(); b.st = st;
    if (threadIdx.x == 0) (void)xb_add(&bar[XB_XCNT(b.x)], 1u);
    return b;
}
__device__ __forceinline__ void xcd_barrier_complete(unsigned* bar, unsigned x, unsigned& nloc, unsigned& nx) {
    const unsigned G = gridDim.x * gridDim.y * gridDim.z;
    unsigned sum, cnt, mine, sp = 0u;
    for (;;) {
        sum = 0u; cnt = 0u; mine = 0u;
#pragma unroll
        for (unsigned j = 0; j < 16; ++j) { const unsigned c = xb_ld(&bar[XB_XCNT(j)]); sum += c; cnt += (c > 0u) ? 1u : 0u; mine = (j == x) ? c : mine; }
        if (sum == G) break;
        __builtin_amdgcn_s_sleep(1);
        if ((++sp & 255u) == 0u) { if (xb_ld(&bar[XB_TMO])) break; if (sp > XB_SPIN_CAP) { atomicAdd(&bar[XB_TMO], 1u); break; } }
    }
    nloc = mine > 0u ? mine : 1u; nx = cnt > 0u ? cnt : 1u;
}

__device__ __forceinline__ void xcd_barrier(const XcdBarrier& b) {
    asm volatile("s_waitcnt vmcnt(0)" ::: "memory");
    __syncthreads();
    if (threadIdx.x == 0) {
        unsigned* bar = b.bar;
        __builtin_amdgcn_s_waitcnt(0);
        unsigned nloc = b.st[0], nx = b.st[1];
        if (nloc == 0u) { xcd_barrier_complete(bar, b.x, nloc, nx); b.st[0] = nloc; b.st[1] = nx; }
        const unsigned old = xb_add(&bar[XB_XSUB(b.x)], 1u);
        const unsigned gen = old / nloc;
        if (old + 1u == (gen + 1u) * nloc) {
            __builtin_amdgcn_fence(__ATOMIC_RELEASE, "agent");
            asm volatile("s_waitcnt vmcnt(0)" ::: "memory");
            const unsigned og = xb_add(&bar[XB_TOP], 1u);
            const unsigned tg = og / nx;
            if (og + 1u == (tg + 1u) * nx) xb_add(&bar[XB_TOPGEN], 1u);
            else XB_SPIN(xb_ld(&bar[XB_TOPGEN]) == tg, bar);
            __builtin_amdgcn_fence(__ATOMIC_ACQUIRE, "agent");
            xb_add(&bar[XB_XGEN(b.x)], 1u);
            asm volatile("s_waitcnt vmcnt(0)" ::: "memory");
        } else {
            XB_SPIN(xb_ld(&bar[XB_XGEN(b.x)]) == gen, bar);
            __builtin_amdgcn_fence(__ATOMIC_ACQUIRE, "agent");
            asm volatile("s_waitcnt vmcnt(0)" ::: "memory");
        }
    }
    __syncthreads();
}

namespace cg = cooperative_groups;
#ifndef PROBE_DUP
#define PROBE_DUP 0
#endif
#define DUPN(k) ((PROBE_DUP == (k)) ? 2 : 1)
constexpr int MEGA_LDS = LDS_PHASE_BYTES + 256;
struct MegaArgs { const float* in[20]; float* out; unsigned char* ws; };
DEVI const float* karg_in(int i) { const char* kp = (const char*)__builtin_amdgcn_kernarg_segment_ptr(); asm volatile("" : "+s"(kp)); return *(const float* const*)(kp + 8 * i); }
DEVI unsigned char* karg_ws() { const char* kp = (const char*)__builtin_amdgcn_kernarg_segment_ptr(); asm volatile("" : "+s"(kp)); return *(unsigned char* const*)(kp + 168); }
DEVI float* karg_out() { const char* kp = (const char*)__builtin_amdgcn_kernarg_segment_ptr(); asm volatile("" : "+s"(kp)); return *(float* const*)(kp + 160); }
__global__ __launch_bounds__(512, 2) void mega_fwd(MegaArgs a) {
    extern __shared__ __attribute__((aligned(16))) unsigned char lds[];
    cg::grid_group grid = cg::this_grid();
    volatile __attribute__((address_space(3))) unsigned* MISC = (volatile __attribute__((address_space(3))) unsigned*)((__attribute__((address_space(3))) unsigned char*)lds + LDS_PHASE_BYTES);
    if (threadIdx.x < 64) MISC[threadIdx.x] = 0u;
    __syncthreads();
    (void)xcd_barrier_post((unsigned*)(a.ws + WS_CTL) + 4096, MISC + 8);
#define GRID_BAR() do { XcdBarrier b_; b_.bar = (unsigned*)(a.ws + WS_CTL) + 4096; b_.x = xb_xcc_id(); b_.st = (volatile __attribute__((address_space(3))) unsigned*)((__attribute__((address_space(3))) unsigned char*)lds + LDS_PHASE_BYTES) + 8; xcd_barrier(b_); } while (0)
    const int G = gridDim.x;
#define PHASE_IDS const int tid = opaque_tid(), lane = tid & 63, wave = tid >> 6, gw = blockIdx.x * 8 + wave, ngw = G * 8; (void)tid; (void)lane; (void)gw; (void)ngw; float* scr = (float*)lds + wave * (64 * 33); (void)scr
    const float* x = a.in[0]; const float* c = a.in[1]; const float* ctx = a.in[2]; const float* c_ctx = a.in[3];
    const float* w_ada = a.in[4]; const float* b_ada = a.in[5]; const float* norm_pre = a.in[6]; const float* norm_post = a.in[7];
    const float* w_in = a.in[8]; const float* w_out = a.in[9];
    float* out = a.out; unsigned char* ws = a.ws;
    float* MOD = (float*)(ws + WS_MOD); float* ROPE = (float*)(ws + WS_ROPE); float* GATES = (float*)(ws + WS_GATES);
    bf16_t* WOUT = (bf16_t*)(ws + WS_WOUT); bf16_t* WIN = (bf16_t*)(ws + WS_WIN); float* XC = (float*)(ws + WS_XC);
    bf16_t* H = (bf16_t*)(ws + WS_H); bf16_t* HM = (bf16_t*)(ws + WS_HM); bf16_t* P = (bf16_t*)(ws + WS_P);
    bf16_t* Y = H; bf16_t* Y2 = HM;

    { PHASE_IDS;
    for (int u = blockIdx.x; u < 192; u += G) mod_unit(u, c, c_ctx, w_ada, b_ada, MOD, (float*)lds);
    for (int i = blockIdx.x * 512 + tid; i < 1024; i += G * 512) { const int pos = i >> 4, f = i & 15; const float inv = powf(10000.f, -(float)f / 16.f); const float ang = (float)pos * inv;
        ROPE[2 * i] = cosf(ang); ROPE[2 * i + 1] = sinf(ang); }
    {
        const bool light = (G == 256) && ((int)blockIdx.x < 192);
        const int nv = (G == 256) ? (light ? 5 : 9) : 1, v0 = (G == 256) ? (light ? gw * 5 : 192 * 8 * 5 + (gw - 192 * 8) * 9) : gw, nvw = (G == 256) ? 12288 : ngw;
        for (int q = 0; q < nv; ++q) {
            const int vw_ = v0 + q;
            for (int it = vw_; it < 12288; it += nvw) {
                if (it < 8192) transpose_item(w_in, INC, DM, NP, WIN, scr, it, lane);
                else if (it < 10240) transpose_item(w_out, DM, DM, DM, WOUT, scr, it - 8192, lane);
                else transpose_item(w_out + (size_t)DM * DM, DM, DM, DM, WOUT + (size_t)DM * DM, scr, it - 10240, lane);
            }
        }
    } }
    grid.sync();
    norm_phase<false>(x, ctx, nullptr, nullptr, nullptr, nullptr, nullptr, MOD, norm_pre, w_in + NP, H, GATES, (char*)lds);
    GRID_BAR();
    for (int l = 0; l < 2; ++l) {
        const float lam_init = l == 0 ? 0.2f : 0.35550906759f;
        const float* mod_l = MOD + (size_t)l * 9 * MODW;
        for (int rep_ = 0; rep_ < DUPN(2); ++rep_)
        { pg8::Gemm g{H, WIN, NTOK, NP, DM}; pg8::StaticOrder S; S.init(NTOK, NP, G, (int)blockIdx.x); pg8::EpiInProj E{P, NP, ROPE};
          pg8::gemm_phase<pg8::EpiInProj, pg8::StaticOrder, true, true>((PG8_LAS unsigned char*)lds, g, S, E); }
        GRID_BAR();
        mls::qkconv_phase(P, Y, a.in[15] + (size_t)l * 3 * 1024, a.in[16] + l * 1024);
        GRID_BAR();
        mls::mlstm_phase(P, Y, GATES, HM, a.in[17] + l * 8, a.in[18] + l * 8, l == 0, (char*)lds);
        att::attn_phase(P, Y, a.in[10] + l * 64, a.in[11] + l * 64, a.in[12] + l * 64, a.in[13] + l * 64, a.in[14] + l * 128, lam_init, l == 0,
                        (unsigned*)(a.ws + WS_CTL) + 8192 + l * 512, (volatile __attribute__((address_space(3))) unsigned*)((__attribute__((address_space(3))) unsigned char*)lds + LDS_PHASE_BYTES) + 16, (char*)lds);
        GRID_BAR();
        { PHASE_IDS; const int nrows = l == 0 ? NTOK : NLAT; for (int row = gw; row < nrows; row += ngw) finish_row(P, HM, a.in[19] + l * 1024, Y, row, lane); }
        GRID_BAR();
        for (int rep_ = 0; rep_ < DUPN(5); ++rep_)
        { const int M = l == 0 ? NTOK : NLAT; pg8::Gemm g{Y, WOUT + (size_t)l * DM * DM, M, DM, DM}; pg8::StaticOrder S; S.init(M, DM, G, (int)blockIdx.x); pg8::EpiBf16 E{Y2, DM};
          pg8::gemm_phase<pg8::EpiBf16, pg8::StaticOrder, true, true>((PG8_LAS unsigned char*)lds, g, S, E); }
        if (l == 0) { PHASE_IDS;
            const int nbusy = (NTOK / 256) * (DM / 256) - 2 * G;
            if (nbusy >= 0 && nbusy < G) { if ((int)blockIdx.x >= nbusy) transpose_items(w_in + (size_t)DM * INC, INC, DM, NP, WIN, scr, ((int)blockIdx.x - nbusy) * 8 + wave, (G - nbusy) * 8, lane); }
            else transpose_items(w_in + (size_t)DM * INC, INC, DM, NP, WIN, scr, gw, ngw, lane);
        }
        GRID_BAR();
        if (l == 0) {
            norm_phase<true>(x, ctx, Y2, mod_l, norm_post, out, XC, MOD + (size_t)9 * MODW, norm_pre + DM, w_in + (size_t)DM * INC + NP, H, GATES, (char*)lds);
            GRID_BAR();
        } else { PHASE_IDS;
            for (int row = gw; row < NLAT; row += ngw) {
                float4 v[8];
                load_row(out + (size_t)row * DM, v, lane);
                post_regs(v, Y2 + (size_t)row * DM, mod_l + (size_t)(row / SEQ) * MODW + 2 * DM, norm_post + DM, out + (size_t)row * DM, lane);
            }
        }
    }
}

extern "C" void kernel_launch(void* const* d_in, const int* in_sizes, int n_in, void* d_out, int out_size, void* d_ws, size_t ws_size, hipStream_t stream) {
    (void)in_sizes; (void)n_in; (void)out_size; (void)ws_size;
    static int grid_blocks = 0;
    if (!grid_blocks) {
        int dev = 0, cus = 0, per_cu = 0;
        (void)hipGetDevice(&dev);
        (void)hipDeviceGetAttribute(&cus, hipDeviceAttributeMultiprocessorCount, dev);
        (void)hipFuncSetAttribute((const void*)mega_fwd, hipFuncAttributeMaxDynamicSharedMemorySize, MEGA_LDS);
        (void)hipOccupancyMaxActiveBlocksPerMultiprocessor(&per_cu, (const void*)mega_fwd, 512, MEGA_LDS);
        if (per_cu < 1) per_cu = 1;
        if (per_cu > 1) per_cu = 1;
        grid_blocks = cus * per_cu;
    }
    (void)hipMemsetAsync((char*)d_ws + WS_CTL, 0, 65536, stream);
    MegaArgs a{};
    for (int i = 0; i < 20; ++i) a.in[i] = (const float*)d_in[i];
    a.out = (float*)d_out; a.ws = (unsigned char*)d_ws;
    void* args[] = {&a};
    (void)hipLaunchCooperativeKernel((const void*)mega_fwd, dim3(grid_blocks), dim3(512), args, (size_t)MEGA_LDS, stream);
}
```

Baseline: 2.787 ms.

## Restructure diff-attention unit with LDS Q staging, async K/V loads and DPP reductions

```diff
diff --git a/kernel.hip b/kernel.hip
--- a/kernel.hip
+++ b/kernel.hip
@@ -21,16 +21,16 @@
 DEVI float bf2f(bf16_t v) { return __uint_as_float(((unsigned)v) << 16); }
 DEVI bf16_t f2bf(float f) { unsigned u = __float_as_uint(f); return (bf16_t)((u + 0x7fffu + ((u >> 16) & 1u)) >> 16); }
 DEVI unsigned pk2(float lo, float hi) { return (unsigned)f2bf(lo) | ((unsigned)f2bf(hi) << 16); }
-DEVI float wave_sum(float v) {
-#pragma unroll
-    for (int o = 32; o > 0; o >>= 1) v += __shfl_xor(v, o);
+DEVI float row16_sum(float v) {
+    v += __builtin_bit_cast(float, __builtin_amdgcn_update_dpp(0, __builtin_bit_cast(int, v), 0xB1, 0xF, 0xF, false));
+    v += __builtin_bit_cast(float, __builtin_amdgcn_update_dpp(0, __builtin_bit_cast(int, v), 0x4E, 0xF, 0xF, false));
+    v += __builtin_bit_cast(float, __builtin_amdgcn_update_dpp(0, __builtin_bit_cast(int, v), 0x141, 0xF, 0xF, false));
+    v += __builtin_bit_cast(float, __builtin_amdgcn_update_dpp(0, __builtin_bit_cast(int, v), 0x140, 0xF, 0xF, false));
     return v;
 }
-DEVI float wave_max(float v) {
-#pragma unroll
-    for (int o = 32; o > 0; o >>= 1) v = fmaxf(v, __shfl_xor(v, o));
-    return v;
-}
+DEVI float rl_f(float v, int l) { return __builtin_bit_cast(float, __builtin_amdgcn_readlane(__builtin_bit_cast(int, v), l)); }
+DEVI float wave_sum(float v) { v = row16_sum(v); return (rl_f(v, 0) + rl_f(v, 16)) + (rl_f(v, 32) + rl_f(v, 48)); }
+DEVI float half_sum(float v, int hi) { v = row16_sum(v); const float a = rl_f(v, 0) + rl_f(v, 16), b = rl_f(v, 32) + rl_f(v, 48); return hi ? b : a; }
 DEVI float silu_f(float x) { return x / (1.f + expf(-x)); }
 DEVI float sigmoid_f(float x) { return 1.f / (1.f + expf(-x)); }
 
@@ -303,6 +303,34 @@
     if (d0 == 0) { p0 = __builtin_amdgcn_mfma_f32_32x32x16_bf16(b0, qr[0], negm, 0, 0, 0); p1 = __builtin_amdgcn_mfma_f32_32x32x16_bf16(b1, qr[0], negm, 0, 0, 0); }
     else { p0 = __builtin_amdgcn_mfma_f32_32x32x16_bf16(b0, qr[d0], p0, 0, 0, 0); p1 = __builtin_amdgcn_mfma_f32_32x32x16_bf16(b1, qr[d0], p1, 0, 0, 0); } }
 }
+__device__ __forceinline__ void qkt_lds(f32x16& p0, f32x16& p1, const char* Ks, const char* qrow  , float mh, int r32, int hi, int sub) {
+#pragma unroll
+  for (int r = 0; r < 16; ++r) { p0[r] = -mh; p1[r] = -mh; }
+#pragma unroll
+  for (int d0 = 0; d0 < 4; ++d0) { const int cb = (sub * 64 + d0 * 16 + hi * 8) * 2;
+    const bf16x8 qf = *reinterpret_cast<const bf16x8*>(qrow + d0 * 32);
+    const bf16x8 b0 = *reinterpret_cast<const bf16x8*>(Ks + KSWZ(r32, cb));
+    const bf16x8 b1 = *reinterpret_cast<const bf16x8*>(Ks + KSWZ(32 + r32, cb));
+    p0 = __builtin_amdgcn_mfma_f32_32x32x16_bf16(b0, qf, p0, 0, 0, 0);
+    p1 = __builtin_amdgcn_mfma_f32_32x32x16_bf16(b1, qf, p1, 0, 0, 0); }
+}
+__device__ __forceinline__ void partialSM2(f32x16& p0, f32x16& p1, float& mhat, float& alpha) {
+  float a = fmaxf(fmaxf(p0[0], p0[1]), p1[0]), b2 = fmaxf(fmaxf(p0[2], p0[3]), p1[1]); a = fmaxf(fmaxf(a, p1[2]), p1[3]);
+#pragma unroll
+  for (int r = 4; r < 16; r += 4) { a = fmaxf(fmaxf(a, p0[r]), p0[r + 1]); b2 = fmaxf(fmaxf(b2, p0[r + 2]), p0[r + 3]); a = fmaxf(fmaxf(a, p1[r]), p1[r + 1]); b2 = fmaxf(fmaxf(b2, p1[r + 2]), p1[r + 3]); }
+  float rm = fmaxf(a, b2);
+  { auto rr = __builtin_amdgcn_permlane32_swap(__float_as_uint(rm), __float_as_uint(rm), false, false);
+    rm = fmaxf(__uint_as_float(rr[0]), __uint_as_float(rr[1])); }
+  alpha = 1.f;
+  if (__builtin_expect(__any(rm > THRL), 0)) {
+    const float dl = fmaxf(rm, 0.f); mhat += dl;
+#pragma unroll
+    for (int r = 0; r < 16; ++r) { p0[r] -= dl; p1[r] -= dl; }
+    alpha = __builtin_amdgcn_exp2f(-dl);
+  }
+#pragma unroll
+  for (int r = 0; r < 16; ++r) p0[r] = __builtin_amdgcn_exp2f(p0[r]);
+}
 __device__ __forceinline__ int v_st(int k, int c) { const int kk = (k & ~0xC) | ((k & 4) << 1) | ((k & 8) >> 1); return ((kk >> 3) * 4 + (c >> 5)) * 512 + ((kk & 7) * 32 + (c & 31)) * 2; }
 __device__ __forceinline__ int v_rd_base(int lane) { return ((lane & 3) << 3) | (((lane >> 2) & 3) << 6) | (((lane >> 4) & 1) << 5) | (((lane >> 5) & 1) << 8); }
 constexpr int v_rd_off(int d0, int ks, int half) { return d0 * 512 + ks * 4096 + half * 2048; }
@@ -325,105 +353,85 @@
 }
 __device__ __forceinline__ long ktile_row(int b, int t) { return t < 4 ? (long)(NLAT + b * CTXL + 64 * t) : (long)(b * SEQ + 64 * (t - 4)); }
 
-__device__ __forceinline__ void attn_unit(const bf16_t* __restrict__ Pm, bf16_t* __restrict__ Y, long qrow0, int b, int hh, int NT, float lam, float lam_init,
-                                          const float* __restrict__ subln, char* lds) {
-  const int tid = opaque_tid(), wid = tid >> 6, lane = tid & 63, r32 = lane & 31, hi = lane >> 5;
-  const int sub = wid & 1, pr = wid >> 1;
+constexpr int QROWS2 = 256, QT_ROWB = 272, QT_OFF = 2 * SHM_V + 2 * SHM_K + NW * 64 * 4, SHM_ATTN2 = QT_OFF + NW * 32 * QT_ROWB;
+static_assert(SHM_ATTN2 <= LDS_PHASE_BYTES, "attention LDS map");
+__device__ __forceinline__ void attn_unit2(const bf16_t* __restrict__ Pm, bf16_t* __restrict__ Y, long qrow0, int b, int hh, int NT, float lam, float lam_init,
+                                           const float* __restrict__ subln, char* lds) {
+  const int tid = opaque_tid(), wid = __builtin_amdgcn_readfirstlane(tid >> 6), lane = tid & 63, r32 = lane & 31, hi = lane >> 5;
   char* V_lds = lds; char* K_lds = lds + 2 * SHM_V;
   float* ws = (float*)(lds + 2 * SHM_V + 2 * SHM_K) + wid * 64; float* li_l = ws; float* al_l = ws + 32;
-  float mhat = 0.f, l_reg = 0; f32x16 o[4] = {}; f32x16 negm = {}; bf16x8 qr[4];
-  const bf16_t* Qw = Pm + (qrow0 + pr * QBLK + r32) * NP + C_QA + hh * 128 + sub * 64 + hi * 8;
-#pragma unroll
-  for (int d0 = 0; d0 < 4; ++d0) qr[d0] = *reinterpret_cast<const bf16x8*>(Qw + d0 * 16);
-  const int sr = tid >> 4, sc = (tid & 15) * 8, vst0 = v_st(sr, sc), vst1 = v_st(32 + sr, sc);
+  char* qt = lds + QT_OFF + wid * (32 * QT_ROWB);
+  const long wrow0 = qrow0 + wid * QBLK;
+#pragma unroll
+  for (int c8 = 0; c8 < 8; ++c8) { const int row = c8 * 4 + (lane >> 4), ch = lane & 15;
+    *(uint4*)(qt + row * QT_ROWB + ch * 16) = *(const uint4*)(Pm + (wrow0 + row) * NP + C_QA + hh * 128 + ch * 8); }
+  float mh0 = 0.f, mh1 = 0.f, l0 = 0.f, l1 = 0.f; f32x16 o0[4] = {}, o1[4] = {};
   const int vb0 = (int)(uintptr_t)V_lds + v_rd_base(lane);
-  const bf16_t* Kcol = Pm + C_KA + hh * 128 + sc; const bf16_t* Vcol = Pm + C_VA + hh * 128 + sc;
-  struct { bf16x8 vs0, vs1, ks0, ks1; } sr_[1];
-#define SLOAD(i, t) do { const long r0_ = ktile_row(b, (t)) + sr; \
-    sr_[i].vs0 = *reinterpret_cast<const bf16x8*>(Vcol + r0_ * NP); sr_[i].vs1 = *reinterpret_cast<const bf16x8*>(Vcol + (r0_ + 32) * NP); \
-    sr_[i].ks0 = *reinterpret_cast<const bf16x8*>(Kcol + r0_ * NP); sr_[i].ks1 = *reinterpret_cast<const bf16x8*>(Kcol + (r0_ + 32) * NP); } while (0)
-#define SWRITE(bb, i) do { *(bf16x8*)(V_lds + (bb) * SHM_V + vst0) = sr_[i].vs0; *(bf16x8*)(V_lds + (bb) * SHM_V + vst1) = sr_[i].vs1; const int kc = sc * 2; \
-    *(bf16x8*)(K_lds + (bb) * SHM_K + KSWZ(sr, kc)) = sr_[i].ks0; *(bf16x8*)(K_lds + (bb) * SHM_K + KSWZ(32 + sr, kc)) = sr_[i].ks1; } while (0)
-#define SWAIT() asm volatile("s_waitcnt vmcnt(0)" ::: "memory")
-#define RESC(a) do { if (__any((a) < 1.f)) { if (hi == 0) al_l[r32] = (a); asm volatile("s_waitcnt lgkmcnt(0)" ::: "memory"); \
+  const unsigned ldsb = (unsigned)(uintptr_t)lds + (unsigned)(wid * 2048);
+#define SDMA(t, bb) do { const char* tb_ = (const char*)(Pm + ktile_row(b, (t)) * NP + hh * 128); int ln_ = lane; asm volatile("" : "+v"(ln_)); \
+    _Pragma("unroll") for (int i2 = 0; i2 < 2; ++i2) { const int sl = (wid * 2 + i2) * 64 + ln_; \
+      const int krow = sl >> 4, kch = (sl & 15) ^ (krow & 7); const int kof = (krow * NP + C_KA + kch * 8) * 2; \
+      const int kk = (sl >> 7) * 8 + ((sl & 31) >> 2), vc = ((sl >> 5) & 3) * 32 + (sl & 3) * 8, vk = (kk & ~0xC) | ((kk & 4) << 1) | ((kk & 8) >> 1); const int vof = (vk * NP + C_VA + vc) * 2; \
+    __builtin_amdgcn_global_load_lds((const unsigned*)(tb_ + vof), (__attribute__((address_space(3))) unsigned*)(ldsb + (unsigned)((bb) * SHM_V + i2 * 1024)), 16, 0, 0); \
+    __builtin_amdgcn_global_load_lds((const unsigned*)(tb_ + kof), (__attribute__((address_space(3))) unsigned*)(ldsb + (unsigned)(2 * SHM_V + (bb) * SHM_K + i2 * 1024)), 16, 0, 0); } } while (0)
+#define RESC(o, a) do { if (__any((a) < 1.f)) { if (hi == 0) al_l[r32] = (a); asm volatile("s_waitcnt lgkmcnt(0)" ::: "memory"); \
     _Pragma("unroll") for (int d = 0; d < 4; ++d) _Pragma("unroll") for (int r = 0; r < 16; ++r) o[d][r] *= al_l[crow(r, hi)]; } } while (0)
-  f32x16 pA0, pA1, pB0, pB1; float alA, alB; bf16x8 pa0, pa1, pa2, pa3;
-  constexpr int SE = 0, SO = 0;
-  SLOAD(SE, 0); asm volatile("s_waitcnt vmcnt(0)" ::: "memory"); SWRITE(0, SE); __syncthreads();
-  qkt(pA0, pA1, K_lds, qr, negm, r32, hi, sub); partialSM(pA0, pA1, mhat, negm, alA);
-  SLOAD(SO, 1);
-  SWAIT(); SWRITE(1, SO); __syncthreads();
-  for (int j = 1; j + 1 < NT; j += 2) {
-    SBAR(); qkt(pB0, pB1, K_lds + SHM_K, qr, negm, r32, hi, sub);
-    finishSM(pA0, pA1, alA, l_reg, pa0, pa1, pa2, pa3); SBAR();
-    SLOAD(SO, j + 1); SBAR();
-    pv_d0(o, vb0, pa0, pa1, pa2, pa3); partialSM(pB0, pB1, mhat, negm, alB);
-    __syncthreads(); SWAIT(); SWRITE(0, SE);
-    RESC(alB); __syncthreads();
-    SBAR(); qkt(pA0, pA1, K_lds, qr, negm, r32, hi, sub);
-    finishSM(pB0, pB1, alB, l_reg, pa0, pa1, pa2, pa3); SBAR();
-    SLOAD(SE, j + 2); SBAR();
-    pv_d0(o, vb0 + SHM_V, pa0, pa1, pa2, pa3); partialSM(pA0, pA1, mhat, negm, alA);
-    __syncthreads(); SWAIT(); SWRITE(1, SO);
-    RESC(alA); __syncthreads();
+#define SUBSTEP(SUB, MH, LSUM, OACC, KB, VB) do { \
+    f32x16 p0, p1; float al; bf16x8 pa0, pa1, pa2, pa3; \
+    qkt_lds(p0, p1, (KB), qt + r32 * QT_ROWB + ((SUB) * 64 + hi * 8) * 2, (MH), r32, hi, (SUB)); \
+    partialSM2(p0, p1, (MH), al); \
+    RESC(OACC, al); \
+    finishSM(p0, p1, al, (LSUM), pa0, pa1, pa2, pa3); SBAR(); \
+    pv_d0((OACC), (VB), pa0, pa1, pa2, pa3); SBAR(); } while (0)
+  SDMA(0, 0); asm volatile("s_waitcnt vmcnt(0)" ::: "memory"); __syncthreads();
+  for (int t = 0; t < NT; ++t) {
+    const int cur = t & 1;
+    if (t + 1 < NT) SDMA(t + 1, cur ^ 1);
+    SBAR();
+    SUBSTEP(0, mh0, l0, o0, K_lds + cur * SHM_K, vb0 + cur * SHM_V);
+    SUBSTEP(1, mh1, l1, o1, K_lds + cur * SHM_K, vb0 + cur * SHM_V);
+    asm volatile("s_waitcnt vmcnt(0)" ::: "memory");
+    __syncthreads();
   }
-  SBAR(); qkt(pB0, pB1, K_lds + SHM_K, qr, negm, r32, hi, sub);
-  finishSM(pA0, pA1, alA, l_reg, pa0, pa1, pa2, pa3); SBAR();
-  pv_d0(o, vb0, pa0, pa1, pa2, pa3); partialSM(pB0, pB1, mhat, negm, alB);
-  __syncthreads(); RESC(alB);
-  finishSM(pB0, pB1, alB, l_reg, pa0, pa1, pa2, pa3); SBAR();
-  pv_d0(o, vb0 + SHM_V, pa0, pa1, pa2, pa3);
-  if (hi == 0) li_l[r32] = l_reg; asm volatile("s_waitcnt lgkmcnt(0)" ::: "memory");
-  const float fac = sub ? lam : 1.f;
-#pragma unroll
-  for (int r = 0; r < 16; ++r) { const float rl = fac * __builtin_amdgcn_rcpf(li_l[crow(r, hi)]);
-#pragma unroll
-    for (int d0 = 0; d0 < 4; ++d0) o[d0][r] *= rl; }
-  __syncthreads();
-  float* XB = (float*)lds + pr * 4096;
-  if (sub == 1) {
-#pragma unroll
-    for (int d0 = 0; d0 < 4; ++d0)
-#pragma unroll
-      for (int r = 0; r < 16; ++r) XB[(d0 * 16 + r) * 64 + lane] = o[d0][r];
+  if (hi == 0) { li_l[r32] = l0; al_l[r32] = l1; } asm volatile("s_waitcnt lgkmcnt(0)" ::: "memory");
+#pragma unroll
+  for (int c8 = 0; c8 < 8; ++c8) { const int row = c8 * 4 + (lane >> 4), ch = lane & 15;
+    *(uint4*)(qt + row * QT_ROWB + ch * 16) = *(const uint4*)(Pm + (wrow0 + row) * NP + C_GA + hh * 128 + ch * 8); }
+  float ss[16];
+#pragma unroll
+  for (int r = 0; r < 16; ++r) { const float ra = __builtin_amdgcn_rcpf(li_l[crow(r, hi)]), rb = lam * __builtin_amdgcn_rcpf(al_l[crow(r, hi)]); float a = 0.f;
+#pragma unroll
+    for (int d0 = 0; d0 < 4; ++d0) { o0[d0][r] = o0[d0][r] * ra - o1[d0][r] * rb; a += o0[d0][r] * o0[d0][r]; }
+    ss[r] = a; }
+#pragma unroll
+  for (int r = 0; r < 16; ++r) {
+    ss[r] = rsqrtf(half_sum(ss[r], hi) * (1.f / 128.f) + EPS) * (1.f - lam_init);
   }
-  __syncthreads();
-  if (sub == 0) {
-    float ss[16];
-#pragma unroll
-    for (int r = 0; r < 16; ++r) { float a = 0.f;
-#pragma unroll
-      for (int d0 = 0; d0 < 4; ++d0) { o[d0][r] -= XB[(d0 * 16 + r) * 64 + lane]; a += o[d0][r] * o[d0][r]; }
-      ss[r] = a; }
-#pragma unroll
-    for (int r = 0; r < 16; ++r) {
-#pragma unroll
-      for (int off = 1; off < 32; off <<= 1) ss[r] += __shfl_xor(ss[r], off);
-      ss[r] = rsqrtf(ss[r] * (1.f / 128.f) + EPS) * (1.f - lam_init);
-    }
-    float sw[4];
-#pragma unroll
-    for (int d0 = 0; d0 < 4; ++d0) sw[d0] = subln[d0 * 32 + r32];
-#pragma unroll
-    for (int r = 0; r < 16; ++r) { const long row = qrow0 + pr * QBLK + crow(r, hi);
-      const bf16_t* gp = Pm + row * NP + C_GA + hh * 128 + r32; bf16_t* yp = Y + row * DM + hh * 128 + r32;
-#pragma unroll
-      for (int d0 = 0; d0 < 4; ++d0) { const float g = bf2f(gp[d0 * 32]); yp[d0 * 32] = f2bf(o[d0][r] * ss[r] * sw[d0] * (g / (1.f + __expf(-g)))); } }
-  }
-  __syncthreads();
-#undef SLOAD
-#undef SWRITE
-#undef SWAIT
+  float sw[4];
+#pragma unroll
+  for (int d0 = 0; d0 < 4; ++d0) sw[d0] = subln[d0 * 32 + r32];
+  asm volatile("s_waitcnt vmcnt(0) lgkmcnt(0)" ::: "memory");
+#pragma unroll
+  for (int r = 0; r < 16; ++r) { bf16_t* tp = (bf16_t*)(qt + crow(r, hi) * QT_ROWB) + r32;
+#pragma unroll
+    for (int d0 = 0; d0 < 4; ++d0) { const float g = bf2f(tp[d0 * 32]); tp[d0 * 32] = f2bf(o0[d0][r] * ss[r] * sw[d0] * (g / (1.f + __expf(-g)))); } }
+  asm volatile("s_waitcnt lgkmcnt(0)" ::: "memory");
+#pragma unroll
+  for (int c8 = 0; c8 < 8; ++c8) { const int row = c8 * 4 + (lane >> 4), ch = lane & 15;
+    *(uint4*)(Y + (wrow0 + row) * DM + hh * 128 + ch * 8) = *(const uint4*)(qt + row * QT_ROWB + ch * 16); }
+  asm volatile("s_waitcnt lgkmcnt(0)" ::: "memory");
+#undef SDMA
 #undef RESC
+#undef SUBSTEP
 }
 __device__ __forceinline__ void attn_phase(const bf16_t* __restrict__ Pm, bf16_t* __restrict__ Y, const float* lq1, const float* lk1, const float* lq2, const float* lk2,
                                            const float* __restrict__ subln, float lam_init, bool ctx_out, unsigned* qcnt  ,
                                            volatile __attribute__((address_space(3))) unsigned* bcast, char* lds) {
   const int tid = opaque_tid(), lane = tid & 63;
-  const float lam = expf(wave_sum(lq1[lane] * lk1[lane])) - expf(wave_sum(lq2[lane] * lk2[lane])) + lam_init;
+  const float lam = rl_f(expf(wave_sum(lq1[lane] * lk1[lane])) - expf(wave_sum(lq2[lane] * lk2[lane])) + lam_init, 0);
   const int G = gridDim.x, bx = blockIdx.x; const int vcu = (G % 8 == 0) ? (bx % 8) * (G / 8) + bx / 8 : bx;
   const int g0 = (G == 256) ? (vcu >> 5) : (bx & 7);
-  const int nun = 128 + (ctx_out ? 16 : 0);
+  const int nun = 64 + (ctx_out ? 8 : 0);
   for (int gi = 0; gi < 8; ++gi) {
     const int g = (g0 + gi) & 7;
     for (;;) {
@@ -432,8 +440,8 @@
       const int u = (int)bcast[0];
       __syncthreads();
       if (u >= nun) break;
-      if (u < 128) { const int bh = g * 8 + (u >> 4), qb = u & 15, b = bh >> 3, hh = bh & 7; attn_unit(Pm, Y, (long)b * SEQ + qb * QROWS, b, hh, 36, lam, lam_init, subln, lds); }
-      else { const int v = u - 128, bh = g * 8 + (v >> 1), qb = v & 1, b = bh >> 3, hh = bh & 7; attn_unit(Pm, Y, (long)NLAT + b * CTXL + qb * QROWS, b, hh, 4, lam, lam_init, subln, lds); }
+      if (u < 64) { const int bh = g * 8 + (u >> 3), qb = u & 7, b = bh >> 3, hh = bh & 7; attn_unit2(Pm, Y, (long)b * SEQ + qb * QROWS2, b, hh, 36, lam, lam_init, subln, lds); }
+      else { const int bh = g * 8 + (u - 64), b = bh >> 3, hh = bh & 7; attn_unit2(Pm, Y, (long)NLAT + b * CTXL, b, hh, 4, lam, lam_init, subln, lds); }
     }
   }
 }
@@ -559,7 +567,8 @@
           *(uint2*)(s_lds + l * SSTRB + (sblk * 16 + 4 * kg) * 2) = w;
           rs[(sblk * 4 + kg) * 64 + l] = sum;
         } else if ((lblk == 0 && sblk == 1) || (lblk == 2 && sblk == 3)) {
-          *(uint2*)(s_lds + (lblk * 16 + lr) * SSTRB + (sblk * 16 + 4 * kg) * 2) = make_uint2(0u, 0u);
+          uint2 z_; z_.x = 0u; z_.y = 0u; asm volatile("" : "+v"(z_.x), "+v"(z_.y));
+          *(uint2*)(s_lds + (lblk * 16 + lr) * SSTRB + (sblk * 16 + 4 * kg) * 2) = z_;
         }
       }
       { const int l = tid >> 3, part = tid & 7; float a = 0.f;
@@ -883,76 +892,83 @@
 DEVI const float* karg_in(int i) { const char* kp = (const char*)__builtin_amdgcn_kernarg_segment_ptr(); asm volatile("" : "+s"(kp)); return *(const float* const*)(kp + 8 * i); }
 DEVI unsigned char* karg_ws() { const char* kp = (const char*)__builtin_amdgcn_kernarg_segment_ptr(); asm volatile("" : "+s"(kp)); return *(unsigned char* const*)(kp + 168); }
 DEVI float* karg_out() { const char* kp = (const char*)__builtin_amdgcn_kernarg_segment_ptr(); asm volatile("" : "+s"(kp)); return *(float* const*)(kp + 160); }
-__global__ __launch_bounds__(512, 2) void mega_fwd(MegaArgs a) {
+typedef const __attribute__((address_space(4))) MegaArgs* KArgP;
+DEVI KArgP kargs() {
+    const unsigned long long p = (unsigned long long)__builtin_amdgcn_kernarg_segment_ptr();
+    unsigned lo = (unsigned)p, hi = (unsigned)(p >> 32);
+    asm volatile("" : "+s"(lo), "+s"(hi));
+    lo = __builtin_amdgcn_readfirstlane(lo); hi = __builtin_amdgcn_readfirstlane(hi);
+    return (KArgP)(((unsigned long long)hi << 32) | lo);
+}
+#define LAS3 __attribute__((address_space(3)))
+__global__ __launch_bounds__(512, 2) void mega_fwd(MegaArgs a_unused) {
+    (void)a_unused;
     extern __shared__ __attribute__((aligned(16))) unsigned char lds[];
     cg::grid_group grid = cg::this_grid();
-    volatile __attribute__((address_space(3))) unsigned* MISC = (volatile __attribute__((address_space(3))) unsigned*)((__attribute__((address_space(3))) unsigned char*)lds + LDS_PHASE_BYTES);
-    if (threadIdx.x < 64) MISC[threadIdx.x] = 0u;
-    __syncthreads();
-    (void)xcd_barrier_post((unsigned*)(a.ws + WS_CTL) + 4096, MISC + 8);
-#define GRID_BAR() do { XcdBarrier b_; b_.bar = (unsigned*)(a.ws + WS_CTL) + 4096; b_.x = xb_xcc_id(); b_.st = (volatile __attribute__((address_space(3))) unsigned*)((__attribute__((address_space(3))) unsigned char*)lds + LDS_PHASE_BYTES) + 8; xcd_barrier(b_); } while (0)
-    const int G = gridDim.x;
-#define PHASE_IDS const int tid = opaque_tid(), lane = tid & 63, wave = tid >> 6, gw = blockIdx.x * 8 + wave, ngw = G * 8; (void)tid; (void)lane; (void)gw; (void)ngw; float* scr = (float*)lds + wave * (64 * 33); (void)scr
-    const float* x = a.in[0]; const float* c = a.in[1]; const float* ctx = a.in[2]; const float* c_ctx = a.in[3];
-    const float* w_ada = a.in[4]; const float* b_ada = a.in[5]; const float* norm_pre = a.in[6]; const float* norm_post = a.in[7];
-    const float* w_in = a.in[8]; const float* w_out = a.in[9];
-    float* out = a.out; unsigned char* ws = a.ws;
-    float* MOD = (float*)(ws + WS_MOD); float* ROPE = (float*)(ws + WS_ROPE); float* GATES = (float*)(ws + WS_GATES);
-    bf16_t* WOUT = (bf16_t*)(ws + WS_WOUT); bf16_t* WIN = (bf16_t*)(ws + WS_WIN); float* XC = (float*)(ws + WS_XC);
-    bf16_t* H = (bf16_t*)(ws + WS_H); bf16_t* HM = (bf16_t*)(ws + WS_HM); bf16_t* P = (bf16_t*)(ws + WS_P);
-    bf16_t* Y = H; bf16_t* Y2 = HM;
-
-    { PHASE_IDS;
-    for (int u = blockIdx.x; u < 192; u += G) mod_unit(u, c, c_ctx, w_ada, b_ada, MOD, (float*)lds);
-    for (int i = blockIdx.x * 512 + tid; i < 1024; i += G * 512) { const int pos = i >> 4, f = i & 15; const float inv = powf(10000.f, -(float)f / 16.f); const float ang = (float)pos * inv;
-        ROPE[2 * i] = cosf(ang); ROPE[2 * i + 1] = sinf(ang); }
-    {
-        const bool light = (G == 256) && ((int)blockIdx.x < 192);
-        const int nv = (G == 256) ? (light ? 5 : 9) : 1, v0 = (G == 256) ? (light ? gw * 5 : 192 * 8 * 5 + (gw - 192 * 8) * 9) : gw, nvw = (G == 256) ? 12288 : ngw;
-        for (int q = 0; q < nv; ++q) {
-            const int vw_ = v0 + q;
-            for (int it = vw_; it < 12288; it += nvw) {
-                if (it < 8192) transpose_item(w_in, INC, DM, NP, WIN, scr, it, lane);
-                else if (it < 10240) transpose_item(w_out, DM, DM, DM, WOUT, scr, it - 8192, lane);
-                else transpose_item(w_out + (size_t)DM * DM, DM, DM, DM, WOUT + (size_t)DM * DM, scr, it - 10240, lane);
-            }
-        }
-    } }
+    { volatile LAS3 unsigned* MISC = (volatile LAS3 unsigned*)((LAS3 unsigned char*)lds + LDS_PHASE_BYTES);
+      if (threadIdx.x < 64) MISC[threadIdx.x] = 0u;
+      __syncthreads();
+      (void)xcd_barrier_post((unsigned*)(kargs()->ws + WS_CTL) + 4096, MISC + 8); }
+#define GRID_BAR() do { XcdBarrier b_; b_.bar = (unsigned*)(kargs()->ws + WS_CTL) + 4096; b_.x = xb_xcc_id(); b_.st = (volatile LAS3 unsigned*)((LAS3 unsigned char*)lds + LDS_PHASE_BYTES) + 8; xcd_barrier(b_); } while (0)
+#define PHASE_IDS const int G = gridDim.x; const int tid = opaque_tid(), lane = tid & 63, wave = tid >> 6, gw = blockIdx.x * 8 + wave, ngw = G * 8; (void)tid; (void)lane; (void)gw; (void)ngw; float* scr = (float*)lds + wave * (64 * 33); (void)scr
+#define WSP(T, off) ((T*)(A->ws + (off)))
+
+    { PHASE_IDS; KArgP A = kargs();
+      const float* w_in = A->in[8]; const float* w_out = A->in[9]; bf16_t* WIN = WSP(bf16_t, WS_WIN); bf16_t* WOUT = WSP(bf16_t, WS_WOUT); float* ROPE = WSP(float, WS_ROPE);
+      for (int u = blockIdx.x; u < 192; u += G) mod_unit(u, A->in[1], A->in[3], A->in[4], A->in[5], WSP(float, WS_MOD), (float*)lds);
+      for (int i = blockIdx.x * 512 + tid; i < 1024; i += G * 512) { const int pos = i >> 4, f = i & 15; const float inv = powf(10000.f, -(float)f / 16.f); const float ang = (float)pos * inv;
+          ROPE[2 * i] = cosf(ang); ROPE[2 * i + 1] = sinf(ang); }
+      {
+          const bool light = (G == 256) && ((int)blockIdx.x < 192);
+          const int nv = (G == 256) ? (light ? 5 : 9) : 1, v0 = (G == 256) ? (light ? gw * 5 : 192 * 8 * 5 + (gw - 192 * 8) * 9) : gw, nvw = (G == 256) ? 12288 : ngw;
+          for (int q = 0; q < nv; ++q) {
+              const int vw_ = v0 + q;
+              for (int it = vw_; it < 12288; it += nvw) {
+                  if (it < 8192) transpose_item(w_in, INC, DM, NP, WIN, scr, it, lane);
+                  else if (it < 10240) transpose_item(w_out, DM, DM, DM, WOUT, scr, it - 8192, lane);
+                  else transpose_item(w_out + (size_t)DM * DM, DM, DM, DM, WOUT + (size_t)DM * DM, scr, it - 10240, lane);
+              }
+          }
+      } }
     grid.sync();
-    norm_phase<false>(x, ctx, nullptr, nullptr, nullptr, nullptr, nullptr, MOD, norm_pre, w_in + NP, H, GATES, (char*)lds);
+    { KArgP A = kargs();
+      norm_phase<false>(A->in[0], A->in[2], nullptr, nullptr, nullptr, nullptr, nullptr, WSP(float, WS_MOD), A->in[6], A->in[8] + NP, WSP(bf16_t, WS_H), WSP(float, WS_GATES), (char*)lds); }
     GRID_BAR();
     for (int l = 0; l < 2; ++l) {
-        const float lam_init = l == 0 ? 0.2f : 0.35550906759f;
-        const float* mod_l = MOD + (size_t)l * 9 * MODW;
         for (int rep_ = 0; rep_ < DUPN(2); ++rep_)
-        { pg8::Gemm g{H, WIN, NTOK, NP, DM}; pg8::StaticOrder S; S.init(NTOK, NP, G, (int)blockIdx.x); pg8::EpiInProj E{P, NP, ROPE};
+        { KArgP A = kargs();
+          pg8::Gemm g{WSP(bf16_t, WS_H), WSP(bf16_t, WS_WIN), NTOK, NP, DM}; pg8::StaticOrder S; S.init(NTOK, NP, (int)gridDim.x, (int)blockIdx.x); pg8::EpiInProj E{WSP(bf16_t, WS_P), NP, WSP(float, WS_ROPE)};
           pg8::gemm_phase<pg8::EpiInProj, pg8::StaticOrder, true, true>((PG8_LAS unsigned char*)lds, g, S, E); }
         GRID_BAR();
-        mls::qkconv_phase(P, Y, a.in[15] + (size_t)l * 3 * 1024, a.in[16] + l * 1024);
+        { KArgP A = kargs(); mls::qkconv_phase(WSP(bf16_t, WS_P), WSP(bf16_t, WS_H), A->in[15] + (size_t)l * 3 * 1024, A->in[16] + l * 1024); }
         GRID_BAR();
-        mls::mlstm_phase(P, Y, GATES, HM, a.in[17] + l * 8, a.in[18] + l * 8, l == 0, (char*)lds);
-        att::attn_phase(P, Y, a.in[10] + l * 64, a.in[11] + l * 64, a.in[12] + l * 64, a.in[13] + l * 64, a.in[14] + l * 128, lam_init, l == 0,
-                        (unsigned*)(a.ws + WS_CTL) + 8192 + l * 512, (volatile __attribute__((address_space(3))) unsigned*)((__attribute__((address_space(3))) unsigned char*)lds + LDS_PHASE_BYTES) + 16, (char*)lds);
+        { KArgP A = kargs(); mls::mlstm_phase(WSP(bf16_t, WS_P), WSP(bf16_t, WS_H), WSP(float, WS_GATES), WSP(bf16_t, WS_HM), A->in[17] + l * 8, A->in[18] + l * 8, l == 0, (char*)lds); }
+        { KArgP A = kargs(); const float lam_init = l == 0 ? 0.2f : 0.35550906759f;
+          att::attn_phase(WSP(bf16_t, WS_P), WSP(bf16_t, WS_H), A->in[10] + l * 64, A->in[11] + l * 64, A->in[12] + l * 64, A->in[13] + l * 64, A->in[14] + l * 128, lam_init, l == 0,
+                          WSP(unsigned, WS_CTL) + 8192 + l * 512, (volatile LAS3 unsigned*)((LAS3 unsigned char*)lds + LDS_PHASE_BYTES) + 16, (char*)lds); }
         GRID_BAR();
-        { PHASE_IDS; const int nrows = l == 0 ? NTOK : NLAT; for (int row = gw; row < nrows; row += ngw) finish_row(P, HM, a.in[19] + l * 1024, Y, row, lane); }
+        { PHASE_IDS; KArgP A = kargs(); const bf16_t* P = WSP(bf16_t, WS_P); const bf16_t* HM = WSP(bf16_t, WS_HM); bf16_t* Y = WSP(bf16_t, WS_H); const float* mn = A->in[19] + l * 1024;
+          const int nrows = l == 0 ? NTOK : NLAT; for (int row = gw; row < nrows; row += ngw) finish_row(P, HM, mn, Y, row, lane); }
         GRID_BAR();
         for (int rep_ = 0; rep_ < DUPN(5); ++rep_)
-        { const int M = l == 0 ? NTOK : NLAT; pg8::Gemm g{Y, WOUT + (size_t)l * DM * DM, M, DM, DM}; pg8::StaticOrder S; S.init(M, DM, G, (int)blockIdx.x); pg8::EpiBf16 E{Y2, DM};
+        { KArgP A = kargs(); const int M = l == 0 ? NTOK : NLAT;
+          pg8::Gemm g{WSP(bf16_t, WS_H), WSP(bf16_t, WS_WOUT) + (size_t)l * DM * DM, M, DM, DM}; pg8::StaticOrder S; S.init(M, DM, (int)gridDim.x, (int)blockIdx.x); pg8::EpiBf16 E{WSP(bf16_t, WS_HM), DM};
           pg8::gemm_phase<pg8::EpiBf16, pg8::StaticOrder, true, true>((PG8_LAS unsigned char*)lds, g, S, E); }
-        if (l == 0) { PHASE_IDS;
+        if (l == 0) { PHASE_IDS; KArgP A = kargs(); const float* w_in1 = A->in[8] + (size_t)DM * INC; bf16_t* WIN = WSP(bf16_t, WS_WIN);
             const int nbusy = (NTOK / 256) * (DM / 256) - 2 * G;
-            if (nbusy >= 0 && nbusy < G) { if ((int)blockIdx.x >= nbusy) transpose_items(w_in + (size_t)DM * INC, INC, DM, NP, WIN, scr, ((int)blockIdx.x - nbusy) * 8 + wave, (G - nbusy) * 8, lane); }
-            else transpose_items(w_in + (size_t)DM * INC, INC, DM, NP, WIN, scr, gw, ngw, lane);
+            if (nbusy >= 0 && nbusy < G) { if ((int)blockIdx.x >= nbusy) transpose_items(w_in1, INC, DM, NP, WIN, scr, ((int)blockIdx.x - nbusy) * 8 + wave, (G - nbusy) * 8, lane); }
+            else transpose_items(w_in1, INC, DM, NP, WIN, scr, gw, ngw, lane);
         }
         GRID_BAR();
         if (l == 0) {
-            norm_phase<true>(x, ctx, Y2, mod_l, norm_post, out, XC, MOD + (size_t)9 * MODW, norm_pre + DM, w_in + (size_t)DM * INC + NP, H, GATES, (char*)lds);
+            { KArgP A = kargs(); float* MOD = WSP(float, WS_MOD);
+              norm_phase<true>(A->in[0], A->in[2], WSP(bf16_t, WS_HM), MOD, A->in[7], A->out, WSP(float, WS_XC), MOD + (size_t)9 * MODW, A->in[6] + DM, A->in[8] + (size_t)DM * INC + NP, WSP(bf16_t, WS_H), WSP(float, WS_GATES), (char*)lds); }
             GRID_BAR();
-        } else { PHASE_IDS;
+        } else { PHASE_IDS; KArgP A = kargs(); float* out = A->out; const bf16_t* Y2 = WSP(bf16_t, WS_HM); const float* mod_l = WSP(float, WS_MOD) + (size_t)9 * MODW; const float* npost = A->in[7] + DM;
             for (int row = gw; row < NLAT; row += ngw) {
                 float4 v[8];
                 load_row(out + (size_t)row * DM, v, lane);
-                post_regs(v, Y2 + (size_t)row * DM, mod_l + (size_t)(row / SEQ) * MODW + 2 * DM, norm_post + DM, out + (size_t)row * DM, lane);
+                post_regs(v, Y2 + (size_t)row * DM, mod_l + (size_t)(row / SEQ) * MODW + 2 * DM, npost, out + (size_t)row * DM, lane);
             }
         }
     }
```

New measurement: 2.674 ms. -4.1%, faster.
